# Performance work log

Measured on AMD Instinct MI355X. Metric: run time of the kernel, lower is better.

Reference implementation:

```python
"""One inference step of a 4-layer YOCO-style hybrid decoder trunk, run for a prompt group and a sample group that share every parameter.

Per-layer pattern (DEPTH=4): layers 0,1 use mixer A (chunked causal gMLP spatial gating); layers 2,3 use mixer B (sliding-window grouped-query attention with learned sinks and ALiBi). Both B layers read ONE shared K/V computed from the residual stream after layer 1.
Every layer: h = LN1(alpha*h + mixer(h)); h = LN2(alpha*h + PEER(h)); h = h + sigmoid(h Wg + bg) * (p[i] Wp).

Inputs:
  x_prompt (BATCH, SEQ, D_MODEL), x_sample (DEC_BATCH, DEC_SEQ, D_MODEL)
  cache_k_win, cache_v_win (DEC_BATCH, min(WINDOW, PAST_LEN), N_KV_HEADS, HEAD_DIM): last window rows of the shared K/V
  p_prompt (DEPTH, BATCH, SEQ, 256), p_sample (DEPTH, DEC_BATCH, DEC_SEQ, 256)
  weights (see setup_inputs)
Outputs (tuple):
  y_prompt (BATCH, SEQ, D_MODEL)
  y_sample (DEC_BATCH, DEC_SEQ, D_MODEL)
  new_k_win_prompt, new_v_win_prompt (BATCH, WINDOW, N_KV_HEADS, HEAD_DIM)
  new_k_win_sample, new_v_win_sample (DEC_BATCH, WINDOW, N_KV_HEADS, HEAD_DIM)  (rolled window buffers)
  new_sgu_v_sample (N_A_LAYERS, DEC_BATCH, DEC_SEQ, D_SGU): normalised v rows of the new chunk opened at PAST_LEN
"""
import jax, jax.numpy as jnp
from jax import lax

D_MODEL = 1024
BATCH = 2
SEQ = 8192
DEPTH = 4
DEC_BATCH = 128
DEC_SEQ = 8
PAST_LEN = 8192

N_A_LAYERS = DEPTH // 2
N_B_LAYERS = DEPTH - N_A_LAYERS
CHUNK = 128
D_SGU = 2 * D_MODEL
SGU_GROUPS = 8
SGU_GROUP_DIM = D_SGU // SGU_GROUPS
HEAD_DIM = 64
N_HEADS = D_MODEL // HEAD_DIM
N_KV_HEADS = max(1, N_HEADS // 8)
GROUP = N_HEADS // N_KV_HEADS
WINDOW = 128
PEER_HEADS = 8
N_KEYS = 128
N_EXPERTS = N_KEYS * N_KEYS
D_KEY = 256
PEER_TOPK = 16
PEER_BLOCK = 256
D_PLE = 256
DEEPNORM_ALPHA = (2.0 * DEPTH) ** 0.25
DEEPNORM_BETA = (8.0 * DEPTH) ** -0.25
LN_EPS = 1e-5


def layer_norm(x, g, b):
    xf = x.astype(jnp.float32)
    mu = jnp.mean(xf, -1, keepdims=True)
    var = jnp.mean(jnp.square(xf - mu), -1, keepdims=True)
    y = (xf - mu) * lax.rsqrt(var + LN_EPS)
    return (y * g.astype(jnp.float32) + b.astype(jnp.float32)).astype(x.dtype)


def alibi_slopes():
    s = [2.0 ** (-8.0 * (h + 1) / N_HEADS) for h in range(N_HEADS)]
    return jnp.asarray(s, jnp.float32).reshape(N_KV_HEADS, GROUP)


def sgu_mixer(x, w_in, b_in, ln_g, ln_b, w_s, b_s, w_out, b_out):
    """Causal chunked spatial gating. x: (B, L, D); chunks of CHUNK start at 128-aligned positions.
    Returns (mixer output (B, L, D), normalised v rows (B, L, D_SGU))."""
    bsz, L, _ = x.shape
    z = jax.nn.gelu(x @ w_in + b_in)
    u, v = jnp.split(z, 2, axis=-1)
    v = layer_norm(v, ln_g, ln_b)
    c = min(L, CHUNK)
    n = L // c
    mask = jnp.tril(jnp.ones((c, c), bool))
    ws = jnp.where(mask, w_s[:, :c, :c], 0.0)
    vc = v.reshape(bsz, n, c, SGU_GROUPS, SGU_GROUP_DIM)
    mixed = jnp.einsum('gts,bnsgc->bntgc', ws, vc) + b_s[:, :c].T[None, None, :, :, None]
    gated = u * mixed.reshape(bsz, L, D_SGU)
    return gated @ w_out + b_out, v


def shared_kv(h, w_kv):
    bsz, L, _ = h.shape
    kv = (h @ w_kv).reshape(bsz, L, 2, N_KV_HEADS, HEAD_DIM)
    return kv[:, :, 0], kv[:, :, 1]


def sink_softmax(s, mask, sinks):
    """s: (..., KV, G, Q, K) float32; sinks: (KV, G). Softmax with an extra per-head sink logit that is dropped."""
    s = jnp.where(mask, s, -jnp.inf)
    sink = sinks.astype(jnp.float32)[:, :, None, None]
    m = jnp.maximum(jnp.max(s, -1, keepdims=True), sink)
    p = jnp.exp(s - m)
    return p / (jnp.sum(p, -1, keepdims=True) + jnp.exp(sink - m))


def window_attn_prompt(x, k, v, w_q, sinks, w_o, slopes):
    """Banded sliding-window attention. x: (B,S,D); k,v: (B,S,KV,HD). Query block n reads key blocks n-1 and n."""
    bsz, S, _ = x.shape
    nb = S // WINDOW
    q = (x @ w_q).reshape(bsz, nb, WINDOW, N_KV_HEADS, GROUP, HEAD_DIM)
    kb = k.reshape(bsz, nb, WINDOW, N_KV_HEADS, HEAD_DIM)
    vb = v.reshape(bsz, nb, WINDOW, N_KV_HEADS, HEAD_DIM)
    pad = ((0, 0), (1, 0), (0, 0), (0, 0), (0, 0))
    kk = jnp.concatenate([jnp.pad(kb, pad)[:, :-1], kb], axis=2)
    vv = jnp.concatenate([jnp.pad(vb, pad)[:, :-1], vb], axis=2)
    s = jnp.einsum('bnqkgd,bnskd->bnkgqs', q, kk).astype(jnp.float32) * (HEAD_DIM ** -0.5)
    qi = jnp.arange(WINDOW)[:, None] + WINDOW
    kj = jnp.arange(2 * WINDOW)[None, :]
    dist = qi - kj
    blk = jnp.arange(nb)[:, None, None]
    valid = (dist >= 0) & (dist < WINDOW) & ((blk > 0) | (kj >= WINDOW))
    s = s - slopes[:, :, None, None] * dist.astype(jnp.float32)
    p = sink_softmax(s, valid[None, :, None, None], sinks)
    o = jnp.einsum('bnkgqs,bnskd->bnqkgd', p.astype(vv.dtype), vv)
    return o.reshape(bsz, S, N_HEADS * HEAD_DIM) @ w_o


def window_attn_sample(x, k_all, v_all, w_q, sinks, w_o, slopes):
    """x: (DB, L, D); k_all, v_all: (DB, Wc+L, KV, HD) = window buffer followed by the new rows."""
    bsz, L, _ = x.shape
    wc = k_all.shape[1] - L
    q = (x @ w_q).reshape(bsz, L, N_KV_HEADS, GROUP, HEAD_DIM)
    s = jnp.einsum('bqkgd,bskd->bkgqs', q, k_all).astype(jnp.float32) * (HEAD_DIM ** -0.5)
    dist = (jnp.arange(L)[:, None] + wc) - jnp.arange(wc + L)[None, :]
    valid = (dist >= 0) & (dist < WINDOW)
    s = s - slopes[:, :, None, None] * dist.astype(jnp.float32)
    p = sink_softmax(s, valid, sinks)
    o = jnp.einsum('bkgqs,bskd->bqkgd', p.astype(v_all.dtype), v_all)
    return o.reshape(bsz, L, N_HEADS * HEAD_DIM) @ w_o


def peer(x, w_q, subkeys, u_tab, v_tab):
    """Product-key retrieval over N_KEYS^2 single-neuron experts, PEER_HEADS heads, top-PEER_TOPK each."""
    shp = x.shape
    xt = x.reshape(-1, D_MODEL)
    T = xt.shape[0]
    blk = min(PEER_BLOCK, T)
    Tp = -(-T // blk) * blk
    xb = jnp.pad(xt, ((0, Tp - T), (0, 0))).reshape(Tp // blk, blk, D_MODEL)

    def one_block(xs):
        q = (xs @ w_q).reshape(blk, PEER_HEADS, 2, D_KEY // 2)
        s = jnp.einsum('thpc,pnc->thpn', q, subkeys).astype(jnp.float32)
        s1, i1 = lax.top_k(s[:, :, 0], PEER_TOPK)
        s2, i2 = lax.top_k(s[:, :, 1], PEER_TOPK)
        cand = (s1[..., :, None] + s2[..., None, :]).reshape(blk, PEER_HEADS, PEER_TOPK * PEER_TOPK)
        cidx = (i1[..., :, None] * N_KEYS + i2[..., None, :]).reshape(blk, PEER_HEADS, PEER_TOPK * PEER_TOPK)
        top_s, pos = lax.top_k(cand, PEER_TOPK)
        eidx = jnp.take_along_axis(cidx, pos, -1).reshape(blk, PEER_HEADS * PEER_TOPK)
        g = jax.nn.softmax(top_s, -1).reshape(blk, PEER_HEADS * PEER_TOPK)
        act = jax.nn.gelu(jnp.einsum('ted,td->te', u_tab[eidx], xs))
        return jnp.einsum('te,ted->td', g.astype(act.dtype) * act, v_tab[eidx])

    y = lax.map(one_block, xb)
    return y.reshape(Tp, D_MODEL)[:T].reshape(shp)


def setup_inputs(seed: int = 0) -> dict:
    key = jax.random.key(seed)
    ks = iter(jax.random.split(key, 48))

    def nrm(shape, scale):
        return jax.random.normal(next(ks), shape, jnp.float32) * scale

    wc = min(WINDOW, PAST_LEN)
    kvd = N_KV_HEADS * HEAD_DIM
    return {
        "x_prompt": nrm((BATCH, SEQ, D_MODEL), 1.0),
        "x_sample": nrm((DEC_BATCH, DEC_SEQ, D_MODEL), 1.0),
        "cache_k_win": nrm((DEC_BATCH, wc, N_KV_HEADS, HEAD_DIM), 1.0),
        "cache_v_win": nrm((DEC_BATCH, wc, N_KV_HEADS, HEAD_DIM), 1.0),
        "p_prompt": nrm((DEPTH, BATCH, SEQ, D_PLE), 1.0),
        "p_sample": nrm((DEPTH, DEC_BATCH, DEC_SEQ, D_PLE), 1.0),
        "ln1_g": 1.0 + nrm((DEPTH, D_MODEL), 0.02),
        "ln1_b": nrm((DEPTH, D_MODEL), 0.02),
        "ln2_g": 1.0 + nrm((DEPTH, D_MODEL), 0.02),
        "ln2_b": nrm((DEPTH, D_MODEL), 0.02),
        "sgu_w_in": nrm((N_A_LAYERS, D_MODEL, 2 * D_SGU), D_MODEL ** -0.5),
        "sgu_b_in": nrm((N_A_LAYERS, 2 * D_SGU), 0.02),
        "sgu_ln_g": 1.0 + nrm((N_A_LAYERS, D_SGU), 0.02),
        "sgu_ln_b": nrm((N_A_LAYERS, D_SGU), 0.02),
        "sgu_w_s": nrm((N_A_LAYERS, SGU_GROUPS, CHUNK, CHUNK), 0.5 * CHUNK ** -0.5),
        "sgu_b_s": 1.0 + nrm((N_A_LAYERS, SGU_GROUPS, CHUNK), 0.02),
        "sgu_w_out": nrm((N_A_LAYERS, D_SGU, D_MODEL), DEEPNORM_BETA * D_SGU ** -0.5),
        "sgu_b_out": nrm((N_A_LAYERS, D_MODEL), 0.02),
        "attn_w_kv": nrm((D_MODEL, 2 * kvd), D_MODEL ** -0.5),
        "attn_w_q": nrm((N_B_LAYERS, D_MODEL, N_HEADS * HEAD_DIM), D_MODEL ** -0.5),
        "attn_sinks": nrm((N_B_LAYERS, N_HEADS), 0.5),
        "attn_w_o": nrm((N_B_LAYERS, N_HEADS * HEAD_DIM, D_MODEL), DEEPNORM_BETA * (N_HEADS * HEAD_DIM) ** -0.5),
        "peer_w_q": nrm((DEPTH, D_MODEL, PEER_HEADS * D_KEY), D_MODEL ** -0.5),
        "peer_subkeys": nrm((DEPTH, 2, N_KEYS, D_KEY // 2), (D_KEY // 2) ** -0.5),
        "peer_u": nrm((DEPTH, N_EXPERTS, D_MODEL), D_MODEL ** -0.5),
        "peer_v": nrm((DEPTH, N_EXPERTS, D_MODEL), DEEPNORM_BETA * PEER_HEADS ** -0.5),
        "ple_w": nrm((DEPTH, D_PLE, D_MODEL), D_PLE ** -0.5),
        "ple_gate_w": nrm((DEPTH, D_MODEL, D_MODEL), D_MODEL ** -0.5),
        "ple_gate_b": nrm((DEPTH, D_MODEL), 0.02),
    }


def reference(x_prompt, x_sample, cache_k_win, cache_v_win, p_prompt, p_sample,
              ln1_g, ln1_b, ln2_g, ln2_b,
              sgu_w_in, sgu_b_in, sgu_ln_g, sgu_ln_b, sgu_w_s, sgu_b_s, sgu_w_out, sgu_b_out,
              attn_w_kv, attn_w_q, attn_sinks, attn_w_o,
              peer_w_q, peer_subkeys, peer_u, peer_v,
              ple_w, ple_gate_w, ple_gate_b):
    slopes = alibi_slopes()

    def channel_and_ple(h, p, i):
        h = layer_norm(DEEPNORM_ALPHA * h + peer(h, peer_w_q[i], peer_subkeys[i], peer_u[i], peer_v[i]),
                       ln2_g[i], ln2_b[i])
        gate = jax.nn.sigmoid(h @ ple_gate_w[i] + ple_gate_b[i])
        return h + gate * (p @ ple_w[i])

    hp, hs = x_prompt, x_sample
    sgu_rows = []
    kp = vp = k_all = v_all = None
    for i in range(DEPTH):
        if i < N_A_LAYERS:
            a_args = (sgu_w_in[i], sgu_b_in[i], sgu_ln_g[i], sgu_ln_b[i],
                      sgu_w_s[i], sgu_b_s[i], sgu_w_out[i], sgu_b_out[i])
            mp, _ = sgu_mixer(hp, *a_args)
            ms, v_rows = sgu_mixer(hs, *a_args)
            sgu_rows.append(v_rows)
        else:
            if i == N_A_LAYERS:
                kp, vp = shared_kv(hp, attn_w_kv)
                kn, vn = shared_kv(hs, attn_w_kv)
                k_all = jnp.concatenate([cache_k_win.astype(kn.dtype), kn], axis=1)
                v_all = jnp.concatenate([cache_v_win.astype(vn.dtype), vn], axis=1)
            j = i - N_A_LAYERS
            sinks = attn_sinks[j].reshape(N_KV_HEADS, GROUP)
            mp = window_attn_prompt(hp, kp, vp, attn_w_q[j], sinks, attn_w_o[j], slopes)
            ms = window_attn_sample(hs, k_all, v_all, attn_w_q[j], sinks, attn_w_o[j], slopes)
        hp = layer_norm(DEEPNORM_ALPHA * hp + mp, ln1_g[i], ln1_b[i])
        hs = layer_norm(DEEPNORM_ALPHA * hs + ms, ln1_g[i], ln1_b[i])
        hp = channel_and_ple(hp, p_prompt[i], i)
        hs = channel_and_ple(hs, p_sample[i], i)

    wc = cache_k_win.shape[1]
    new_k_win_prompt = kp[:, -WINDOW:]
    new_v_win_prompt = vp[:, -WINDOW:]
    new_k_win_sample = k_all[:, -wc:]
    new_v_win_sample = v_all[:, -wc:]
    new_sgu_v_sample = jnp.stack(sgu_rows, axis=0)
    return (hp, hs, new_k_win_prompt, new_v_win_prompt, new_k_win_sample, new_v_win_sample, new_sgu_v_sample)
```

## Files before the change

kernel.hip:

```cpp
#include <hip/hip_runtime.h>
#include <cstdio>
#include <cstdint>
namespace pg8 {
#define PG8_LAS __attribute__((address_space(3)))
typedef unsigned short bf16_t;
typedef short bf16x8 __attribute__((ext_vector_type(8)));
typedef float f32x4 __attribute__((ext_vector_type(4)));
typedef unsigned u32x4 __attribute__((ext_vector_type(4)));
constexpr int BM = 256, BK = 64, HALF = 128, HTB = HALF * BK * 2  , STAGE_BYTES = 8 * HTB, NXCD = 8, WGM = 8;

__host__ __device__ __forceinline__ int lds_byte(int r, int c) { const int st = (r >> 4) * 2 + (c >> 5), rr = r & 15, cc = c & 31, ob = rr * 64 + cc * 2; return st * 1024 + (ob ^ (((ob >> 9) & 1) << 5)); }
__host__ __device__ __forceinline__ void stage_rc(int b, int& R, int& C) { const int st = b / 1024, sb = b % 1024, swz = sb ^ (((sb >> 9) & 1) << 5); R = (st >> 1) * 16 + swz / 64; C = (st & 1) * 32 + (swz % 64) / 2; }
__host__ __device__ __forceinline__ int perm32(int rho) { const int n = rho >> 4, i = rho & 15; return 8 * (i >> 2) + 4 * n + (i & 3); }

struct Unit { int pm, pn, pb; };
struct Gemm { const bf16_t* A; const bf16_t* Bt; int M, N, K; };

struct StaticOrder {
    int nM, nN, nwg, G, c, mper;
    __host__ __device__ void init(int M, int N, int G_, int c_, int mper_ = 1 << 28) { nM = M / BM; nN = N / BM; nwg = nM * nN; G = G_; c = c_; mper = mper_; }
    __host__ __device__ bool next(int i, Unit& u) const {
        const long L = (long)i * G + c; if (L >= nwg) return false;
        int wgid = (int)L; { const int q = nwg / NXCD, r = nwg % NXCD, xcd = wgid % NXCD, off = wgid / NXCD; wgid = (xcd < r ? xcd * (q + 1) : r * (q + 1) + (xcd - r) * q) + off; }
        const int nig = WGM * nN, gid = wgid / nig, fm = gid * WGM, gsz = (nM - fm) < WGM ? (nM - fm) : WGM;
        u.pm = fm + ((wgid % nig) % gsz); u.pn = (wgid % nig) / gsz; u.pb = ((u.pm >= mper) + (u.pm >= 2 * mper) + (u.pm >= 3 * mper)) * nN + u.pn; return true;
    }
    __device__ __forceinline__ void a_ready(const Unit&) const {}
    __device__ __forceinline__ void done(const Unit&) const {}
};
__device__ __forceinline__ unsigned cvt_pk_bf16(float lo, float hi) { unsigned r; asm volatile("v_cvt_pk_bf16_f32 %0, %1, %2" : "=v"(r) : "v"(lo), "v"(hi)); return r; }
typedef float f32x2 __attribute__((ext_vector_type(2)));
template <class Epi, class Sched, bool ALIGN_EPI = false, bool SP2 = false>
__device__ __forceinline__ void gemm_phase(PG8_LAS unsigned char* lds, const Gemm g, const Sched& S, const Epi& E, int tid_in) {
    int tid_ = tid_in; asm volatile("" : "+v"(tid_));
    const int tid = tid_, wid = __builtin_amdgcn_readfirstlane(tid >> 6), lane = tid & 63, wr = wid >> 2, wc = wid & 3, fr = lane & 15, fq = lane >> 4;
    const int K = g.K, nt = K / BK;
    unsigned voffA[2], voffB[2];
#pragma unroll
    for (int i = 0; i < 2; ++i) { int R, C; stage_rc(tid * 16 + i * 8192, R, C); const int Rb = Epi::PERM ? ((R & ~31) + perm32(R & 31)) : R;
        voffA[i] = (unsigned)(R * K + C) * 2u; voffB[i] = (unsigned)(Rb * K + C) * 2u; }
    const size_t kstep = (size_t)(BK * 2);
    const size_t hstep = (size_t)HALF * K * 2;
    const size_t tstep = 2 * hstep;
    const unsigned ldsw = (unsigned)wid * 1024u;
    const int aoff = lds_byte(wr * 64 + fr, fq * 8), boff = lds_byte(wc * 32 + fr, fq * 8);
#define PG8_SA(b, h) (((b) * 2 + (h)) * HTB)
#define PG8_SB(b, h) ((4 + (b) * 2 + (h)) * HTB)
#define PG8_STAGE(bufoff, gbase, voff) do { _Pragma("unroll") for (int _i = 0; _i < 2; ++_i) \
        __builtin_amdgcn_global_load_lds((const unsigned*)((const char*)(gbase) + (voff)[_i]), (PG8_LAS unsigned*)(lds + (bufoff) + ldsw + _i * 8192), 16, 0, 0); } while (0)
#define PG8_LDA(dst, b, h) do { _Pragma("unroll") for (int m = 0; m < 4; ++m) _Pragma("unroll") for (int k = 0; k < 2; ++k) dst[m][k] = *(const PG8_LAS bf16x8*)(lds + PG8_SA(b, h) + aoff + m * 2048 + k * 1024); } while (0)
#define PG8_LDB(dst, b, h) do { _Pragma("unroll") for (int n = 0; n < 2; ++n) _Pragma("unroll") for (int k = 0; k < 2; ++k) dst[n][k] = *(const PG8_LAS bf16x8*)(lds + PG8_SB(b, h) + boff + n * 2048 + k * 1024); } while (0)
#define PG8_MMA(ai, bj, At, Bt) do { __builtin_amdgcn_s_setprio(1); _Pragma("unroll") for (int m = 0; m < 4; ++m) _Pragma("unroll") for (int n = 0; n < 2; ++n) _Pragma("unroll") for (int k = 0; k < 2; ++k) \
        acc[ai][bj][m][n] = __builtin_amdgcn_mfma_f32_16x16x32_bf16(Bt[n][k], At[m][k], acc[ai][bj][m][n], 0, 0, 0); __builtin_amdgcn_s_setprio(0); } while (0)
#define PG8_WAIT_V(n) asm volatile("s_waitcnt vmcnt(" #n ")" ::: "memory")
#define PG8_WAIT_L(n) asm volatile("s_waitcnt lgkmcnt(" #n ")" ::: "memory")
#define PG8_BAR __builtin_amdgcn_s_barrier()
#define PG8_SCHED __builtin_amdgcn_sched_barrier(0)
    Unit cur, nxt; int ui = 0;
    if (!S.next(0, cur)) return;
    f32x4 acc[2][2][4][2];
#pragma unroll
    for (int a = 0; a < 2; ++a)
#pragma unroll
        for (int b = 0; b < 2; ++b)
#pragma unroll
            for (int m = 0; m < 4; ++m)
#pragma unroll
                for (int n = 0; n < 2; ++n) acc[a][b][m][n] = (f32x4){0.f, 0.f, 0.f, 0.f};
    bf16x8 At[4][2], B0[2][2], B1[2][2];
    const char* cA = (const char*)g.A + (size_t)cur.pm * tstep; const char* cB = (const char*)g.Bt + (size_t)cur.pb * tstep;
    S.a_ready(cur);
    if constexpr (SP2) {
        PG8_STAGE(PG8_SB(0, 0), cB, voffB); PG8_STAGE(PG8_SB(0, 1), cB + hstep, voffB); PG8_STAGE(PG8_SA(0, 0), cA, voffA); PG8_STAGE(PG8_SA(0, 1), cA + hstep, voffA);
        if (wr == 1) PG8_BAR;
        PG8_WAIT_V(2); PG8_BAR;
        PG8_STAGE(PG8_SB(1, 0), cB + kstep, voffB); PG8_STAGE(PG8_SA(1, 0), cA + kstep, voffA); PG8_STAGE(PG8_SB(1, 1), cB + hstep + kstep, voffB);
        PG8_WAIT_V(6); PG8_BAR;
    } else {
        PG8_STAGE(PG8_SB(0, 0), cB, voffB); PG8_STAGE(PG8_SA(0, 0), cA, voffA); PG8_STAGE(PG8_SB(0, 1), cB + hstep, voffB); PG8_STAGE(PG8_SA(0, 1), cA + hstep, voffA);
        if (wr == 1) PG8_BAR;
        PG8_WAIT_V(4); PG8_BAR;
        PG8_STAGE(PG8_SB(1, 0), cB + kstep, voffB); PG8_STAGE(PG8_SA(1, 0), cA + kstep, voffA); PG8_STAGE(PG8_SB(1, 1), cB + hstep + kstep, voffB);
        PG8_WAIT_V(6); PG8_BAR;
    }
    for (;;) {
        const bool has_next = S.next(ui + 1, nxt);
        const char* nA = has_next ? (const char*)g.A + (size_t)nxt.pm * tstep : cA; const char* nB = has_next ? (const char*)g.Bt + (size_t)nxt.pb * tstep : cB;
        for (int t = 0; t < nt; t += 2) {
            const bool last = (t == nt - 2);
            const char* a1 = cA + (size_t)(t + 1) * kstep;
            const char* a2 = last ? nA : cA + (size_t)(t + 2) * kstep; const char* b2 = last ? nB : cB + (size_t)(t + 2) * kstep;
            const char* a3 = a2 + kstep; const char* b3 = b2 + kstep;
            if (last && has_next) S.a_ready(nxt);
            if constexpr (SP2) {
            PG8_LDB(B0, 0, 0); PG8_LDB(B1, 0, 1); PG8_SCHED; PG8_LDA(At, 0, 0); PG8_STAGE(PG8_SA(1, 1), a1 + hstep, voffA);
            PG8_WAIT_V(8); PG8_WAIT_L(0); PG8_BAR; PG8_MMA(0, 0, At, B0); PG8_MMA(0, 1, At, B1); PG8_BAR; PG8_SCHED;
            PG8_LDA(At, 0, 1); PG8_STAGE(PG8_SB(0, 0), b2, voffB); PG8_STAGE(PG8_SB(0, 1), b2 + hstep, voffB); PG8_STAGE(PG8_SA(0, 0), a2, voffA);
            PG8_WAIT_V(8); PG8_WAIT_L(0); PG8_BAR; PG8_MMA(1, 0, At, B0); PG8_MMA(1, 1, At, B1); PG8_BAR; PG8_SCHED;
            PG8_LDB(B0, 1, 0); PG8_LDB(B1, 1, 1); PG8_SCHED; PG8_LDA(At, 1, 0); PG8_STAGE(PG8_SA(0, 1), a2 + hstep, voffA);
            PG8_WAIT_V(8); PG8_WAIT_L(0); PG8_BAR; PG8_MMA(0, 0, At, B0); PG8_MMA(0, 1, At, B1); PG8_BAR; PG8_SCHED;
            PG8_LDA(At, 1, 1); PG8_STAGE(PG8_SB(1, 0), b3, voffB); PG8_STAGE(PG8_SB(1, 1), b3 + hstep, voffB); PG8_STAGE(PG8_SA(1, 0), a3, voffA);
            PG8_WAIT_V(8); PG8_WAIT_L(0); PG8_BAR; PG8_MMA(1, 0, At, B0); PG8_MMA(1, 1, At, B1); PG8_BAR; PG8_SCHED;
            } else {
            PG8_LDB(B0, 0, 0); PG8_SCHED; PG8_LDA(At, 0, 0); PG8_STAGE(PG8_SA(1, 1), a1 + hstep, voffA);
            PG8_WAIT_L(8); PG8_BAR; PG8_WAIT_L(0); PG8_MMA(0, 0, At, B0); PG8_BAR; PG8_SCHED;
            PG8_LDB(B1, 0, 1); PG8_STAGE(PG8_SB(0, 0), b2, voffB);
            PG8_BAR; PG8_WAIT_L(0); PG8_MMA(0, 1, At, B1); PG8_BAR;
            PG8_LDA(At, 0, 1); PG8_STAGE(PG8_SA(0, 0), a2, voffA);
            PG8_BAR; PG8_WAIT_L(0); PG8_MMA(1, 0, At, B0); PG8_BAR; PG8_SCHED;
            PG8_STAGE(PG8_SB(0, 1), b2 + hstep, voffB);
            PG8_WAIT_V(6); PG8_BAR; PG8_MMA(1, 1, At, B1); PG8_BAR;
            PG8_LDB(B0, 1, 0); PG8_SCHED; PG8_LDA(At, 1, 0); PG8_STAGE(PG8_SA(0, 1), a2 + hstep, voffA);
            PG8_WAIT_L(8); PG8_BAR; PG8_WAIT_L(0); PG8_MMA(0, 0, At, B0); PG8_BAR; PG8_SCHED;
            PG8_LDB(B1, 1, 1); PG8_STAGE(PG8_SB(1, 0), b3, voffB);
            PG8_BAR; PG8_WAIT_L(0); PG8_MMA(0, 1, At, B1); PG8_BAR;
            PG8_LDA(At, 1, 1); PG8_STAGE(PG8_SA(1, 0), a3, voffA);
            PG8_BAR; PG8_WAIT_L(0); PG8_MMA(1, 0, At, B0); PG8_BAR; PG8_SCHED;
            PG8_STAGE(PG8_SB(1, 1), b3 + hstep, voffB);
            PG8_WAIT_V(6); PG8_BAR; PG8_MMA(1, 1, At, B1); PG8_BAR;
            }
        }
        if constexpr (ALIGN_EPI) { if (wr == 0) PG8_BAR; }
        if constexpr (!Epi::AFTER_DRAIN) { E(acc, cur, wr, wc, fr, fq); S.done(cur); }
        if (!has_next) break;
#pragma unroll
        for (int a = 0; a < 2; ++a)
#pragma unroll
            for (int b = 0; b < 2; ++b)
#pragma unroll
                for (int m = 0; m < 4; ++m)
#pragma unroll
                    for (int n = 0; n < 2; ++n) acc[a][b][m][n] = (f32x4){0.f, 0.f, 0.f, 0.f};
        cur = nxt; cA = nA; cB = nB; ++ui;
        if constexpr (ALIGN_EPI) { if (wr == 1) PG8_BAR; }
    }
    PG8_WAIT_V(0);
    if constexpr (!ALIGN_EPI) { if (wr == 0) PG8_BAR; }
    PG8_BAR;
    if constexpr (Epi::AFTER_DRAIN) { E.fused(acc, cur, wr, wc, fr, fq, lds, wid, lane); S.done(cur); }
#undef PG8_SA
#undef PG8_SB
#undef PG8_STAGE
#undef PG8_LDA
#undef PG8_LDB
#undef PG8_MMA
#undef PG8_WAIT_V
#undef PG8_WAIT_L
#undef PG8_BAR
#undef PG8_SCHED
}
}

#ifndef MK_N_LAUNCHES
#define MK_N_LAUNCHES 1
#endif
constexpr int NWAVES = 8;
constexpr int TP = 16384, TS = 1024, T = TP + TS;
constexpr int D = 1024, DSGU = 2048, NEXP = 16384, DPLE = 256;
constexpr int NPHASE = 34;
constexpr float ALPHA = 1.681792830507429f;
constexpr float LN_EPS = 1e-5f;
constexpr size_t O_YP = 0, O_YS = 16777216, O_KP = 17825792, O_VP = 17858560, O_KS = 17891328, O_VS = 19988480, O_SGU = 22085632, O_END = 26279936;

constexpr size_t MiB = 1u << 20;
constexpr size_t WS_CTL = 0, CTL_ZERO_BYTES = 65536;
constexpr size_t WS_STATS = 925 * MiB;
constexpr size_t WS_WIN = 2 * MiB;
constexpr size_t WS_WOUT = 18 * MiB;
constexpr size_t WS_WQKV = 26 * MiB;
constexpr size_t WS_WQ1 = 29 * MiB;
constexpr size_t WS_WO = 31 * MiB;
constexpr size_t WS_WQK = 35 * MiB;
constexpr size_t WS_PLE = 51 * MiB;
constexpr size_t WS_GATE = 53 * MiB;
constexpr size_t WS_WSB = 61 * MiB;
constexpr size_t WS_PU = 64 * MiB;
constexpr size_t WS_PV = 192 * MiB;
constexpr size_t WS_PBF = 320 * MiB;
constexpr size_t WS_PP = 354 * MiB;
constexpr size_t WS_HF = 490 * MiB;
constexpr size_t WS_HB = 558 * MiB;
constexpr size_t WS_PRE = 592 * MiB;
constexpr size_t WS_Z = 660 * MiB;
constexpr size_t WS_SC = 660 * MiB;
constexpr size_t WS_GATED = 796 * MiB;
constexpr size_t WS_QB = 796 * MiB;
constexpr size_t WS_ATT = 830 * MiB;
constexpr size_t WS_EIDX = 864 * MiB;
constexpr size_t WS_GW = 873 * MiB;
constexpr size_t WS_KVB = 882 * MiB;
constexpr size_t WS_HB2 = 891 * MiB;
constexpr size_t WS_END = 930 * MiB;
constexpr int CW_BAR = 4096;

constexpr int RING_BYTES = 131072;
constexpr int LDSCTL_OFF = RING_BYTES, MISC_OFF = LDSCTL_OFF + 320;
constexpr int LDS_BYTES = 147456;

#define GAS __attribute__((address_space(1)))
#define LAS __attribute__((address_space(3)))
typedef unsigned short bf16;
typedef unsigned v4u __attribute__((ext_vector_type(4)));
typedef unsigned v2u __attribute__((ext_vector_type(2)));
typedef float f32x4 __attribute__((ext_vector_type(4)));
typedef float f32x2 __attribute__((ext_vector_type(2)));
typedef float f32x16 __attribute__((ext_vector_type(16)));
typedef short bf16x8 __attribute__((ext_vector_type(8)));
typedef short s16x4 __attribute__((ext_vector_type(4)));
typedef __bf16 bf16x2v __attribute__((ext_vector_type(2)));
typedef GAS unsigned gu32;
#define RLX_AGENT __ATOMIC_RELAXED, __HIP_MEMORY_SCOPE_AGENT
#define LDS_WAIT() asm volatile("s_waitcnt lgkmcnt(0)" ::: "memory")
#define VM_WAIT() asm volatile("s_waitcnt vmcnt(0)" ::: "memory")
__device__ __forceinline__ unsigned f2bf(float f) { unsigned u = __builtin_bit_cast(unsigned, f); return (u + 0x7fffu + ((u >> 16) & 1u)) >> 16; }
typedef __bf16 bf2v __attribute__((ext_vector_type(2)));
__device__ __forceinline__ unsigned pk2(float lo, float hi) { const bf2v v = {(__bf16)lo, (__bf16)hi}; return __builtin_bit_cast(unsigned, v); }
__device__ __forceinline__ float bflo(unsigned w) { return __builtin_bit_cast(float, w << 16); }
__device__ __forceinline__ float bfhi(unsigned w) { return __builtin_bit_cast(float, w & 0xffff0000u); }
__device__ __forceinline__ float bf2f(bf16 b) { return __builtin_bit_cast(float, ((unsigned)b) << 16); }
__device__ __forceinline__ float dot2_bf16(unsigned w, unsigned x, float acc) { return __builtin_amdgcn_fdot2_f32_bf16(__builtin_bit_cast(bf16x2v, w), __builtin_bit_cast(bf16x2v, x), acc, false); }
__device__ __forceinline__ float fexp2(float x) { return __builtin_amdgcn_exp2f(x); }
__device__ __forceinline__ float frcp(float x) { return __builtin_amdgcn_rcpf(x); }
__device__ __forceinline__ float gelu_tanh(float x) {
    const float t = x * (0.7978845608028654f + 0.035677408136300125f * x * x);
    return x * frcp(1.0f + fexp2(-2.8853900817779268f * t));
}
__device__ __forceinline__ float sigmoidf_(float x) { return frcp(1.0f + fexp2(-1.4426950408889634f * x)); }
__device__ __forceinline__ float row16_sum(float v) {
    v += __builtin_bit_cast(float, __builtin_amdgcn_update_dpp(0, __builtin_bit_cast(int, v), 0xB1, 0xF, 0xF, true));
    v += __builtin_bit_cast(float, __builtin_amdgcn_update_dpp(0, __builtin_bit_cast(int, v), 0x4E, 0xF, 0xF, true));
    v += __builtin_bit_cast(float, __builtin_amdgcn_update_dpp(0, __builtin_bit_cast(int, v), 0x141, 0xF, 0xF, true));
    v += __builtin_bit_cast(float, __builtin_amdgcn_update_dpp(0, __builtin_bit_cast(int, v), 0x140, 0xF, 0xF, true));
    return v;
}

__device__ __forceinline__ float bperm(int src_lane, float v) { return __builtin_bit_cast(float, __builtin_amdgcn_ds_bpermute(src_lane << 2, __builtin_bit_cast(int, v))); }
__device__ __forceinline__ float wave_sum(float v) {
    v = row16_sum(v);
    v += __builtin_bit_cast(float, __builtin_amdgcn_update_dpp(0, __builtin_bit_cast(int, v), 0x142, 0xA, 0xF, false));
    v += __builtin_bit_cast(float, __builtin_amdgcn_update_dpp(0, __builtin_bit_cast(int, v), 0x143, 0xC, 0xF, false));
    return __builtin_bit_cast(float, __builtin_amdgcn_readlane(__builtin_bit_cast(int, v), 63));
}
__device__ __forceinline__ float wave_max(float v) {
    const int ninf = (int)0xff800000u;
    v = fmaxf(v, __builtin_bit_cast(float, __builtin_amdgcn_update_dpp(ninf, __builtin_bit_cast(int, v), 0xB1, 0xF, 0xF, false)));
    v = fmaxf(v, __builtin_bit_cast(float, __builtin_amdgcn_update_dpp(ninf, __builtin_bit_cast(int, v), 0x4E, 0xF, 0xF, false)));
    v = fmaxf(v, __builtin_bit_cast(float, __builtin_amdgcn_update_dpp(ninf, __builtin_bit_cast(int, v), 0x141, 0xF, 0xF, false)));
    v = fmaxf(v, __builtin_bit_cast(float, __builtin_amdgcn_update_dpp(ninf, __builtin_bit_cast(int, v), 0x140, 0xF, 0xF, false)));
    v = fmaxf(v, __builtin_bit_cast(float, __builtin_amdgcn_update_dpp(ninf, __builtin_bit_cast(int, v), 0x142, 0xA, 0xF, false)));
    v = fmaxf(v, __builtin_bit_cast(float, __builtin_amdgcn_update_dpp(ninf, __builtin_bit_cast(int, v), 0x143, 0xC, 0xF, false)));
    return __builtin_bit_cast(float, __builtin_amdgcn_readlane(__builtin_bit_cast(int, v), 63));
}
#define XB_TMO      128
#define XB_XCNT(j)  (256  + 64 * (j))
#define XB_XSUB(j)  (1280 + 64 * (j))
#define XB_XGEN(j)  (2304 + 64 * (j))
#define XB_TOP      3328
#define XB_TOPGEN   3392
#define XCD_BAR_WORDS 3456
#define XB_SPIN_CAP (1u << 18)

__device__ __forceinline__ unsigned xb_ld(unsigned* p)              { return __hip_atomic_load(p, __ATOMIC_RELAXED, __HIP_MEMORY_SCOPE_AGENT); }
__device__ __forceinline__ unsigned xb_add(unsigned* p, unsigned v) { return __hip_atomic_fetch_add(p, v, __ATOMIC_RELAXED, __HIP_MEMORY_SCOPE_AGENT); }
__device__ __forceinline__ unsigned xb_xcc_id() { return (unsigned)__builtin_amdgcn_s_getreg((3 << 11) | 20) & 0xFu; }
#define XB_SPIN(cond, bar) do { unsigned _sp = 0; while (cond) { __builtin_amdgcn_s_sleep(1); \
    if ((++_sp & 255u) == 0u) { if (xb_ld(&(bar)[XB_TMO])) break; if (_sp > XB_SPIN_CAP) { atomicAdd(&(bar)[XB_TMO], 1u); break; } } } } while (0)

struct XcdBarrier {
    unsigned* bar; unsigned x;
    volatile LAS unsigned* st;
};

__device__ __forceinline__ XcdBarrier xcd_barrier_post(unsigned* bar, volatile LAS unsigned* st) {
    XcdBarrier b; b.bar = bar; b.x = xb_xcc_id(); b.st = st;
    if (threadIdx.x == 0) (void)xb_add(&bar[XB_XCNT(b.x)], 1u);
    return b;
}
__device__ __forceinline__ void xcd_barrier_complete(unsigned* bar, unsigned x, unsigned& nloc, unsigned& nx) {
    const unsigned G = gridDim.x * gridDim.y * gridDim.z;
    unsigned sum, cnt, mine, sp = 0u;
    for (;;) {
        sum = 0u; cnt = 0u; mine = 0u;
#pragma unroll
        for (unsigned j = 0; j < 16; ++j) { const unsigned c = xb_ld(&bar[XB_XCNT(j)]); sum += c; cnt += (c > 0u) ? 1u : 0u; mine = (j == x) ? c : mine; }
        if (sum == G) break;
        __builtin_amdgcn_s_sleep(1);
        if ((++sp & 255u) == 0u) { if (xb_ld(&bar[XB_TMO])) break; if (sp > XB_SPIN_CAP) { atomicAdd(&bar[XB_TMO], 1u); break; } }
    }
    nloc = mine > 0u ? mine : 1u; nx = cnt > 0u ? cnt : 1u;
}

__device__ __forceinline__ void xcd_barrier(const XcdBarrier& b, int tid) {
    asm volatile("s_waitcnt vmcnt(0)" ::: "memory");
    __syncthreads();
    if (tid == 0) {
        unsigned* bar = b.bar;
        __builtin_amdgcn_s_waitcnt(0);
        unsigned nloc = b.st[0], nx = b.st[1];
        if (nloc == 0u) { xcd_barrier_complete(bar, b.x, nloc, nx); b.st[0] = nloc; b.st[1] = nx; }
        const unsigned old = xb_add(&bar[XB_XSUB(b.x)], 1u);
        const unsigned gen = old / nloc;
        if (old + 1u == (gen + 1u) * nloc) {
            __builtin_amdgcn_fence(__ATOMIC_RELEASE, "agent");
            asm volatile("s_waitcnt vmcnt(0)" ::: "memory");
            const unsigned og = xb_add(&bar[XB_TOP], 1u);
            const unsigned tg = og / nx;
            if (og + 1u == (tg + 1u) * nx) xb_add(&bar[XB_TOPGEN], 1u);
            else XB_SPIN(xb_ld(&bar[XB_TOPGEN]) == tg, bar);
            __builtin_amdgcn_fence(__ATOMIC_ACQUIRE, "agent");
            xb_add(&bar[XB_XGEN(b.x)], 1u);
            asm volatile("s_waitcnt vmcnt(0)" ::: "memory");
        } else {
            XB_SPIN(xb_ld(&bar[XB_XGEN(b.x)]) == gen, bar);
            __builtin_amdgcn_fence(__ATOMIC_ACQUIRE, "agent");
            asm volatile("s_waitcnt vmcnt(0)" ::: "memory");
        }
    }
    __syncthreads();
}

struct Frame {
    LAS unsigned char* lds;
    volatile LAS unsigned* MISC;
    gu32* ctl;
    int tid, lane, wave, G, bx;
    float* out;
    unsigned char* ws;
};
#define IN_XP 0
#define IN_XS 1
#define IN_CK 2
#define IN_CV 3
#define IN_PPR 4
#define IN_PSA 5
#define IN_LN1G 6
#define IN_LN1B 7
#define IN_LN2G 8
#define IN_LN2B 9
#define IN_WIN 10
#define IN_BIN 11
#define IN_SLNG 12
#define IN_SLNB 13
#define IN_WS 14
#define IN_BS 15
#define IN_WOUT 16
#define IN_BOUT 17
#define IN_WKV 18
#define IN_WQ 19
#define IN_SINK 20
#define IN_WO 21
#define IN_PWQ 22
#define IN_SUBK 23
#define IN_PU 24
#define IN_PV 25
#define IN_PLEW 26
#define IN_GW 27
#define IN_GB 28

typedef const GAS float* CFPtr;
__device__ __forceinline__ const float* inp(int k) {
    const __attribute__((address_space(4))) CFPtr* ka = (const __attribute__((address_space(4))) CFPtr*)__builtin_amdgcn_kernarg_segment_ptr();
    asm volatile("" : "+s"(ka));
    return (const float*)ka[k];
}

using pg8::Unit;
typedef const f32x4 (&AccRef)[2][2][4][2];

struct EpiZ {
    static constexpr bool PERM = true, AFTER_DRAIN = false;
    bf16* Z; const float* bias; float* stats;
    __device__ __forceinline__ void operator()(AccRef acc, const Unit& u, int wr, int wc, int fr, int fq) const {
        asm volatile("" : "+v"(fr), "+v"(fq));
        const int row0 = u.pm * 256 + wr * 64 + fr, col0 = u.pn * 256 + wc * 32 + 8 * fq;
        const bool isv = u.pn >= 8;
        f32x4 bv[2][2];
#pragma unroll
        for (int bj = 0; bj < 2; ++bj)
#pragma unroll
            for (int n = 0; n < 2; ++n) bv[bj][n] = *(const f32x4*)(bias + col0 + bj * 128 + 4 * n);
#pragma unroll
        for (int ai = 0; ai < 2; ++ai)
#pragma unroll
            for (int m = 0; m < 4; ++m) {
                const int row = row0 + ai * 128 + m * 16;
                float s1 = 0.f, s2 = 0.f;
#pragma unroll
                for (int bj = 0; bj < 2; ++bj) {
                    f32x4 v0 = acc[ai][bj][m][0] + bv[bj][0], v1 = acc[ai][bj][m][1] + bv[bj][1];
#pragma unroll
                    for (int e = 0; e < 4; ++e) { v0[e] = gelu_tanh(v0[e]); v1[e] = gelu_tanh(v1[e]); }
                    v4u w; w.x = pk2(v0[0], v0[1]); w.y = pk2(v0[2], v0[3]); w.z = pk2(v1[0], v1[1]); w.w = pk2(v1[2], v1[3]);
                    *(v4u*)(Z + (size_t)row * 4096 + col0 + bj * 128) = w;
                    const float r0 = bflo(w.x), r1 = bfhi(w.x), r2 = bflo(w.y), r3 = bfhi(w.y), r4 = bflo(w.z), r5 = bfhi(w.z), r6 = bflo(w.w), r7 = bfhi(w.w);
                    s1 += ((r0 + r1) + (r2 + r3)) + ((r4 + r5) + (r6 + r7));
                    s2 += ((r0 * r0 + r1 * r1) + (r2 * r2 + r3 * r3)) + ((r4 * r4 + r5 * r5) + (r6 * r6 + r7 * r7));
                }
                if (isv) {
                    const int ln = fq * 16 + fr;
                    s1 += bperm(ln ^ 16, s1); s1 += bperm(ln ^ 32, s1);
                    s2 += bperm(ln ^ 16, s2); s2 += bperm(ln ^ 32, s2);
                    if (fq == 0) *(f32x2*)(stats + ((size_t)row * 32 + (u.pn - 8) * 4 + wc) * 2) = (f32x2){s1, s2};
                }
            }
    }
};

struct EpiPre {
    static constexpr bool PERM = false, AFTER_DRAIN = false;
    bf16* pre; const bf16* hin; const float* bias;
    __device__ __forceinline__ void apply4(int row, int col, f32x4 a) const {
        const size_t o = (size_t)row * D + col;
        const f32x4 bv = bias ? *(const f32x4*)(bias + col) : (f32x4){0.f, 0.f, 0.f, 0.f};
        const v2u hw = *(const v2u*)(hin + o); const f32x4 h = (f32x4){bflo(hw.x), bfhi(hw.x), bflo(hw.y), bfhi(hw.y)};
        { const f32x4 r = h * ALPHA + a + bv; v2u w; w.x = pk2(r[0], r[1]); w.y = pk2(r[2], r[3]); *(v2u*)(pre + o) = w; }
    }
    __device__ __forceinline__ void operator()(AccRef acc, const Unit& u, int wr, int wc, int fr, int fq) const {
        asm volatile("" : "+v"(fr), "+v"(fq));
        const int row0 = u.pm * 256 + wr * 64 + fr, col0 = u.pn * 256 + wc * 32 + 4 * fq;
        f32x4 bv[2][2];
#pragma unroll
        for (int bj = 0; bj < 2; ++bj)
#pragma unroll
            for (int n = 0; n < 2; ++n) bv[bj][n] = bias ? *(const f32x4*)(bias + col0 + bj * 128 + n * 16) : (f32x4){0.f, 0.f, 0.f, 0.f};
#pragma unroll
        for (int ai = 0; ai < 2; ++ai) {
            v2u hq[4][2][2];
#pragma unroll
            for (int m = 0; m < 4; ++m)
#pragma unroll
                for (int bj = 0; bj < 2; ++bj)
#pragma unroll
                    for (int n = 0; n < 2; ++n) hq[m][bj][n] = *(const v2u*)(hin + (size_t)(row0 + ai * 128 + m * 16) * D + col0 + bj * 128 + n * 16);
#pragma unroll
            for (int m = 0; m < 4; ++m) {
                const size_t ro = (size_t)(row0 + ai * 128 + m * 16) * D + col0;
#pragma unroll
                for (int bj = 0; bj < 2; ++bj)
#pragma unroll
                    for (int n = 0; n < 2; ++n) {
                        const v2u hw = hq[m][bj][n]; const f32x4 h = (f32x4){bflo(hw.x), bfhi(hw.x), bflo(hw.y), bfhi(hw.y)};
                        { const f32x4 r = h * ALPHA + acc[ai][bj][m][n] + bv[bj][n]; v2u w; w.x = pk2(r[0], r[1]); w.y = pk2(r[2], r[3]); *(v2u*)(pre + ro + bj * 128 + n * 16) = w; }
                    }
            }
        }
    }
};

struct EpiF32 {
    static constexpr bool PERM = false, AFTER_DRAIN = false;
    unsigned* C; int ldc;
    __device__ __forceinline__ void operator()(AccRef acc, const Unit& u, int wr, int wc, int fr, int fq) const {
        asm volatile("" : "+v"(fr), "+v"(fq));
        const int row0 = u.pm * 128 + wr * 64 + fr, col0 = u.pn * 256 + wc * 32 + 4 * fq;
#pragma unroll
        for (int m = 0; m < 4; ++m) {
            unsigned* rowp = C + (size_t)(row0 + m * 16) * ldc + col0;
#pragma unroll
            for (int bj = 0; bj < 2; ++bj)
#pragma unroll
                for (int n = 0; n < 2; ++n) {
                    const f32x4 a0 = acc[0][bj][m][n], a1 = acc[1][bj][m][n];
                    *(v4u*)(rowp + bj * 128 + n * 16) = (v4u){pk2(a0[0], a1[0]), pk2(a0[1], a1[1]), pk2(a0[2], a1[2]), pk2(a0[3], a1[3])};
                }
        }
    }
};

struct EpiBf {
    static constexpr bool PERM = true, AFTER_DRAIN = false;
    bf16* O; int ldc;
    __device__ __forceinline__ void apply4(int row, int col, f32x4 a) const { v2u w; w.x = pk2(a[0], a[1]); w.y = pk2(a[2], a[3]); *(v2u*)(O + (size_t)row * ldc + col) = w; }
    __device__ __forceinline__ void operator()(AccRef acc, const Unit& u, int wr, int wc, int fr, int fq) const {
        asm volatile("" : "+v"(fr), "+v"(fq));
        const int row0 = u.pm * 256 + wr * 64 + fr, col0 = u.pn * 256 + wc * 32 + 8 * fq;
#pragma unroll
        for (int ai = 0; ai < 2; ++ai)
#pragma unroll
            for (int m = 0; m < 4; ++m) {
                bf16* rowp = O + (size_t)(row0 + ai * 128 + m * 16) * ldc + col0;
#pragma unroll
                for (int bj = 0; bj < 2; ++bj) {
                    const f32x4 v0 = acc[ai][bj][m][0], v1 = acc[ai][bj][m][1];
                    v4u w; w.x = pk2(v0[0], v0[1]); w.y = pk2(v0[2], v0[3]); w.z = pk2(v1[0], v1[1]); w.w = pk2(v1[2], v1[3]);
                    *(v4u*)(rowp + bj * 128) = w;
                }
            }
    }
};

struct EpiGate {
    static constexpr bool PERM = false, AFTER_DRAIN = false;
    const bf16* hin; bf16* hb; const bf16* pp; const float* gb; float* yout;
    __device__ __forceinline__ void apply4(int row, int col, f32x4 acc4) const {
        const size_t o = (size_t)row * D + col;
        const v2u hw = *(const v2u*)(hin + o); const f32x4 h = (f32x4){bflo(hw.x), bfhi(hw.x), bflo(hw.y), bfhi(hw.y)}; const v2u pw = *(const v2u*)(pp + o); const f32x4 a = acc4 + *(const f32x4*)(gb + col);
        f32x4 r;
        r[0] = h[0] + sigmoidf_(a[0]) * bflo(pw.x); r[1] = h[1] + sigmoidf_(a[1]) * bfhi(pw.x);
        r[2] = h[2] + sigmoidf_(a[2]) * bflo(pw.y); r[3] = h[3] + sigmoidf_(a[3]) * bfhi(pw.y);
        if (yout) { *(f32x4*)(yout + o) = r; }
        else { v2u w; w.x = pk2(r[0], r[1]); w.y = pk2(r[2], r[3]); *(v2u*)(hb + o) = w; }
    }
    __device__ __forceinline__ void operator()(AccRef acc, const Unit& u, int wr, int wc, int fr, int fq) const {
        asm volatile("" : "+v"(fr), "+v"(fq));
        const int row0 = u.pm * 256 + wr * 64 + fr, col0 = u.pn * 256 + wc * 32 + 4 * fq;
        f32x4 bv[2][2];
#pragma unroll
        for (int bj = 0; bj < 2; ++bj)
#pragma unroll
            for (int n = 0; n < 2; ++n) bv[bj][n] = *(const f32x4*)(gb + col0 + bj * 128 + n * 16);
#pragma unroll
        for (int ai = 0; ai < 2; ++ai) {
            v2u hq[4][2][2], pq[4][2][2];
#pragma unroll
            for (int m = 0; m < 4; ++m)
#pragma unroll
                for (int bj = 0; bj < 2; ++bj)
#pragma unroll
                    for (int n = 0; n < 2; ++n) { const size_t o = (size_t)(row0 + ai * 128 + m * 16) * D + col0 + bj * 128 + n * 16; hq[m][bj][n] = *(const v2u*)(hin + o); pq[m][bj][n] = *(const v2u*)(pp + o); }
#pragma unroll
            for (int m = 0; m < 4; ++m) {
                const size_t ro = (size_t)(row0 + ai * 128 + m * 16) * D + col0;
#pragma unroll
                for (int bj = 0; bj < 2; ++bj)
#pragma unroll
                    for (int n = 0; n < 2; ++n) {
                        const size_t o = ro + bj * 128 + n * 16;
                        const v2u hw = hq[m][bj][n]; const f32x4 h = (f32x4){bflo(hw.x), bfhi(hw.x), bflo(hw.y), bfhi(hw.y)};
                        const v2u pw = pq[m][bj][n];
                        const f32x4 a = acc[ai][bj][m][n] + bv[bj][n];
                        f32x4 r;
                        r[0] = h[0] + sigmoidf_(a[0]) * bflo(pw.x); r[1] = h[1] + sigmoidf_(a[1]) * bfhi(pw.x);
                        r[2] = h[2] + sigmoidf_(a[2]) * bflo(pw.y); r[3] = h[3] + sigmoidf_(a[3]) * bfhi(pw.y);
                        if (yout) { *(f32x4*)(yout + o) = r; }
                        else { v2u w; w.x = pk2(r[0], r[1]); w.y = pk2(r[2], r[3]); *(v2u*)(hb + o) = w; }
                    }
            }
        }
    }
};

struct EpiQKV {
    static constexpr bool PERM = true, AFTER_DRAIN = false;
    bf16* qb; bf16* kvb; float* out;
    __device__ __forceinline__ void apply4(int row, int col, f32x4 a) const {
        v2u w; w.x = pk2(a[0], a[1]); w.y = pk2(a[2], a[3]); *(v2u*)(qb + (size_t)row * D + col) = w;
    }
    __device__ __forceinline__ void operator()(AccRef acc, const Unit& u, int wr, int wc, int fr, int fq) const {
        asm volatile("" : "+v"(fr), "+v"(fq));
        const int row0 = u.pm * 256 + wr * 64 + fr, cl = wc * 32 + 8 * fq;
        const bool iskv = u.pn >= 4;
#pragma unroll
        for (int ai = 0; ai < 2; ++ai)
#pragma unroll
            for (int m = 0; m < 4; ++m) {
                const int row = row0 + ai * 128 + m * 16;
#pragma unroll
                for (int bj = 0; bj < 2; ++bj) {
                    const f32x4 v0 = acc[ai][bj][m][0], v1 = acc[ai][bj][m][1];
                    v4u w; w.x = pk2(v0[0], v0[1]); w.y = pk2(v0[2], v0[3]); w.z = pk2(v1[0], v1[1]); w.w = pk2(v1[2], v1[3]);
                    const int c = cl + bj * 128;
                    if (!iskv) { *(v4u*)(qb + (size_t)row * D + u.pn * 256 + c) = w; }
                    else {
                        *(v4u*)(kvb + (size_t)row * 256 + c) = w;
                        long widx = -1;
                        size_t base = 0;
                        if (row < TP) { const int s = row & 8191; if (s >= 8064) { widx = (long)(row >> 13) * 128 + (s - 8064); base = (bj == 0) ? O_KP : O_VP; } }
                        else { const int r = row - TP; widx = (long)(r >> 3) * 128 + 120 + (r & 7); base = (bj == 0) ? O_KS : O_VS; }
                        if (widx >= 0) { float* o = out + base + (size_t)widx * 128 + cl; *(f32x4*)o = v0; *(f32x4*)(o + 4) = v1; }
                    }
                }
            }
    }
};

template <class Epi>
__device__ __forceinline__ void sgemm64(Frame& F, const bf16* A, const bf16* Bt, int row_base, int nrt, int nct, int K, const Epi& E) {
    constexpr int PS = 68;
    LAS float* part = (LAS float*)F.lds;
    const int lane = F.lane, fr = lane & 15, fq = lane >> 4, wk = F.wave & 3, wm = F.wave >> 2, kper = K / 4;
    for (int tile = F.bx; tile < nrt * nct; tile += F.G) {
        const int rt = tile / nct, ct = tile % nct, r0 = row_base + rt * 64, c0 = ct * 64;
        f32x4 acc[2][4];
#pragma unroll
        for (int mt = 0; mt < 2; ++mt)
#pragma unroll
            for (int nt = 0; nt < 4; ++nt) acc[mt][nt] = (f32x4){0.f, 0.f, 0.f, 0.f};
        const bf16* Ap = A + (size_t)(r0 + wm * 32 + fr) * K + wk * kper + fq * 8;
        const bf16* Bp = Bt + (size_t)(c0 + fr) * K + wk * kper + fq * 8;
#pragma unroll 4
        for (int ks = 0; ks < kper / 32; ++ks) {
            bf16x8 af[2], bfr[4];
#pragma unroll
            for (int mt = 0; mt < 2; ++mt) af[mt] = *(const bf16x8*)(Ap + (size_t)mt * 16 * K + ks * 32);
#pragma unroll
            for (int nt = 0; nt < 4; ++nt) bfr[nt] = *(const bf16x8*)(Bp + (size_t)nt * 16 * K + ks * 32);
#pragma unroll
            for (int mt = 0; mt < 2; ++mt)
#pragma unroll
                for (int nt = 0; nt < 4; ++nt) acc[mt][nt] = __builtin_amdgcn_mfma_f32_16x16x32_bf16(bfr[nt], af[mt], acc[mt][nt], 0, 0, 0);
        }
#pragma unroll
        for (int mt = 0; mt < 2; ++mt)
#pragma unroll
            for (int nt = 0; nt < 4; ++nt) *(LAS f32x4*)(part + (size_t)((wk * 64 + wm * 32 + mt * 16 + fr) * PS + nt * 16 + 4 * fq)) = acc[mt][nt];
        __syncthreads();
        {
            const int row = F.tid >> 3, cg = (F.tid & 7) * 8;
            f32x4 s0 = (f32x4){0.f, 0.f, 0.f, 0.f}, s1 = (f32x4){0.f, 0.f, 0.f, 0.f};
#pragma unroll
            for (int w = 0; w < 4; ++w) { s0 += *(const LAS f32x4*)(part + (size_t)((w * 64 + row) * PS + cg)); s1 += *(const LAS f32x4*)(part + (size_t)((w * 64 + row) * PS + cg + 4)); }
            E.apply4(r0 + row, c0 + cg, s0); E.apply4(r0 + row, c0 + cg + 4, s1);
        }
        __syncthreads();
    }
}

__device__ __forceinline__ void p0_transpose_item(const float* W, int K, int N, bf16* WT, int row_off, LAS float* scr, int item, int lane) {
    const int nblk = N / 32, kb = item / nblk, nb = item % nblk, k0 = 64 * kb, n0 = 32 * nb;
    f32x4 tv[8];
#pragma unroll
    for (int i = 0; i < 8; ++i) { const int kk = 8 * i + (lane >> 3); tv[i] = *(const f32x4*)(W + (size_t)(k0 + kk) * N + n0 + (lane & 7) * 4); }
#pragma unroll
    for (int i = 0; i < 8; ++i) { const int kk = 8 * i + (lane >> 3); LAS float* d = scr + kk * 33 + (lane & 7) * 4; d[0] = tv[i][0]; d[1] = tv[i][1]; d[2] = tv[i][2]; d[3] = tv[i][3]; }
    LDS_WAIT(); asm volatile("" ::: "memory");
    const int c = lane & 7;
#pragma unroll
    for (int j = 0; j < 4; ++j) { const int n = (lane >> 3) + 8 * j; const LAS float* s = scr + (8 * c) * 33 + n;
        v4u o; o.x = pk2(s[0 * 33], s[1 * 33]); o.y = pk2(s[2 * 33], s[3 * 33]); o.z = pk2(s[4 * 33], s[5 * 33]); o.w = pk2(s[6 * 33], s[7 * 33]);
        *(v4u*)(WT + (size_t)(row_off + n0 + n) * K + k0 + 8 * c) = o; }
    LDS_WAIT(); asm volatile("" ::: "memory");
}
__device__ __forceinline__ void p0_cvt(const float* src, bf16* dst, size_t n8, size_t gt, size_t ngt) {
    for (size_t i = gt; i < n8; i += 4 * ngt) {
        f32x4 a[4], b[4];
#pragma unroll
        for (int r = 0; r < 4; ++r) { const size_t j = (i + r * ngt < n8) ? i + r * ngt : i; a[r] = *(const f32x4*)(src + j * 8); b[r] = *(const f32x4*)(src + j * 8 + 4); }
#pragma unroll
        for (int r = 0; r < 4; ++r) {
            if (i + r * ngt < n8) {
                v4u w; w.x = pk2(a[r][0], a[r][1]); w.y = pk2(a[r][2], a[r][3]); w.z = pk2(b[r][0], b[r][1]); w.w = pk2(b[r][2], b[r][3]);
                *(v4u*)(dst + (i + r * ngt) * 8) = w;
            }
        }
    }
}
__device__ __forceinline__ void p0_cvt8(const float* src, unsigned char* dst, size_t n16, float scale, size_t gt, size_t ngt) {
    for (size_t i = gt; i < n16; i += 4 * ngt) {
        f32x4 a[4][4];
#pragma unroll
        for (int r = 0; r < 4; ++r) { const size_t j = (i + r * ngt < n16) ? i + r * ngt : i;
#pragma unroll
            for (int c = 0; c < 4; ++c) a[r][c] = *(const f32x4*)(src + j * 16 + 4 * c); }
#pragma unroll
        for (int r = 0; r < 4; ++r) {
            if (i + r * ngt < n16) {
                v4u w;
#pragma unroll
                for (int c = 0; c < 4; ++c) {
                    const f32x4 q = a[r][c] * scale;
                    int x = __builtin_amdgcn_cvt_pk_fp8_f32(q[0], q[1], 0, false);
                    x = __builtin_amdgcn_cvt_pk_fp8_f32(q[2], q[3], x, true);
                    w[c] = (unsigned)x;
                }
                *(v4u*)(dst + (i + r * ngt) * 16) = w;
            }
        }
    }
}
__device__ __forceinline__ void table_filler(Frame& F, int layer, int which, int nwg) {
    const int rem = nwg % F.G;
    int k = F.bx, n = F.G;
    if (rem) { if (F.bx < rem) return; k = F.bx - rem; n = F.G - rem; }
    const float* src = inp(which ? IN_PV : IN_PU) + (size_t)layer * NEXP * D;
    unsigned char* dst = (unsigned char*)(F.ws + (which ? WS_PV : WS_PU)) + (size_t)layer * NEXP * D;
    p0_cvt8(src, dst, (size_t)NEXP * D / 16, which ? 16.f : 64.f, (size_t)k * 512 + F.tid, (size_t)n * 512);
}
__device__ __forceinline__ void phase_prologue(Frame& F) {
    unsigned char* ws = F.ws;
    const int gw = F.bx * NWAVES + F.wave, NGW = F.G * NWAVES;
    const size_t gt = (size_t)F.bx * 512 + F.tid, ngt = (size_t)F.G * 512;
    LAS float* scr = (LAS float*)(F.lds + F.wave * 16384);
    {
        constexpr int I_WIN = (1024 / 64) * (4096 / 32), I_WOUT = (2048 / 64) * (1024 / 32), I_SQ = (1024 / 64) * (1024 / 32), I_KV = (1024 / 64) * (256 / 32), I_PLE = (256 / 64) * (1024 / 32);
        constexpr int NIT = 2 * I_WIN + 2 * I_WOUT + 2 * I_SQ + I_KV + 2 * I_SQ + 4 * I_PLE + 4 * I_SQ;
        for (int it = gw; it < NIT; it += NGW) {
            int r = it;
            if (r < 2 * I_WIN) { const int l = r / I_WIN; p0_transpose_item(inp(IN_WIN) + (size_t)l * 1024 * 4096, 1024, 4096, (bf16*)(ws + WS_WIN) + (size_t)l * 4096 * 1024, 0, scr, r % I_WIN, F.lane); continue; } r -= 2 * I_WIN;
            if (r < 2 * I_WOUT) { const int l = r / I_WOUT; p0_transpose_item(inp(IN_WOUT) + (size_t)l * 2048 * 1024, 2048, 1024, (bf16*)(ws + WS_WOUT) + (size_t)l * 1024 * 2048, 0, scr, r % I_WOUT, F.lane); continue; } r -= 2 * I_WOUT;
            if (r < I_SQ) { p0_transpose_item(inp(IN_WQ), 1024, 1024, (bf16*)(ws + WS_WQKV), 0, scr, r, F.lane); continue; } r -= I_SQ;
            if (r < I_SQ) { p0_transpose_item(inp(IN_WQ) + (size_t)1024 * 1024, 1024, 1024, (bf16*)(ws + WS_WQ1), 0, scr, r, F.lane); continue; } r -= I_SQ;
            if (r < I_KV) { p0_transpose_item(inp(IN_WKV), 1024, 256, (bf16*)(ws + WS_WQKV), 1024, scr, r, F.lane); continue; } r -= I_KV;
            if (r < 2 * I_SQ) { const int l = r / I_SQ; p0_transpose_item(inp(IN_WO) + (size_t)l * 1024 * 1024, 1024, 1024, (bf16*)(ws + WS_WO) + (size_t)l * 1024 * 1024, 0, scr, r % I_SQ, F.lane); continue; } r -= 2 * I_SQ;
            if (r < 4 * I_PLE) { const int l = r / I_PLE; p0_transpose_item(inp(IN_PLEW) + (size_t)l * 256 * 1024, 256, 1024, (bf16*)(ws + WS_PLE) + (size_t)l * 1024 * 256, 0, scr, r % I_PLE, F.lane); continue; } r -= 4 * I_PLE;
            { const int l = r / I_SQ; p0_transpose_item(inp(IN_GW) + (size_t)l * 1024 * 1024, 1024, 1024, (bf16*)(ws + WS_GATE) + (size_t)l * 1024 * 1024, 0, scr, r % I_SQ, F.lane); }
        }
    }
    __syncthreads();
    {
        LAS float* sk = (LAS float*)F.lds;
        LAS float* wq = (LAS float*)(F.lds + 128 * 132 * 4);
        for (int it = F.bx; it < 1024; it += F.G) {
            const int l = it >> 8, hp = (it >> 4) & 15, dc = it & 15, p = hp & 1;
            const float* skg = inp(IN_SUBK) + ((size_t)(l * 2 + p) * 128) * 128;
            const float* wqg = inp(IN_PWQ) + (size_t)l * 1024 * 2048 + (size_t)(dc * 64) * 2048 + hp * 128;
            for (int i = F.tid; i < 128 * 32; i += 512) *(LAS f32x4*)(sk + (i >> 5) * 132 + (i & 31) * 4) = *(const f32x4*)(skg + (size_t)i * 4);
            for (int i = F.tid; i < 64 * 32; i += 512) *(LAS f32x4*)(wq + (i >> 5) * 132 + (i & 31) * 4) = *(const f32x4*)(wqg + (size_t)(i >> 5) * 2048 + (i & 31) * 4);
            __syncthreads();
            const int ng = F.tid & 31, dg = F.tid >> 5;
            float a[4][4];
#pragma unroll
            for (int ni = 0; ni < 4; ++ni)
#pragma unroll
                for (int di = 0; di < 4; ++di) a[ni][di] = 0.f;
            for (int c4 = 0; c4 < 32; ++c4) {
                f32x4 sv[4], wv[4];
#pragma unroll
                for (int ni = 0; ni < 4; ++ni) sv[ni] = *(const LAS f32x4*)(sk + (ng + 32 * ni) * 132 + 4 * c4);
#pragma unroll
                for (int di = 0; di < 4; ++di) wv[di] = *(const LAS f32x4*)(wq + (4 * dg + di) * 132 + 4 * c4);
#pragma unroll
                for (int ni = 0; ni < 4; ++ni)
#pragma unroll
                    for (int di = 0; di < 4; ++di)
                        a[ni][di] += (sv[ni][0] * wv[di][0] + sv[ni][1] * wv[di][1]) + (sv[ni][2] * wv[di][2] + sv[ni][3] * wv[di][3]);
            }
#pragma unroll
            for (int ni = 0; ni < 4; ++ni) {
                bf16* o = (bf16*)(ws + WS_WQK) + ((size_t)l * 2048 + hp * 128 + ng + 32 * ni) * 1024 + dc * 64 + 4 * dg;
                v2u w0; w0.x = pk2(a[ni][0], a[ni][1]); w0.y = pk2(a[ni][2], a[ni][3]);
                *(v2u*)o = w0;
            }
            __syncthreads();
        }
    }
    for (int l = 0; l < 4; ++l) {
        p0_cvt(inp(IN_PPR) + (size_t)l * TP * DPLE, (bf16*)(ws + WS_PBF) + (size_t)l * T * DPLE, (size_t)TP * DPLE / 8, gt, ngt);
        p0_cvt(inp(IN_PSA) + (size_t)l * TS * DPLE, (bf16*)(ws + WS_PBF) + ((size_t)l * T + TP) * DPLE, (size_t)TS * DPLE / 8, gt, ngt);
    }
    {
        bf16* hb = (bf16*)(ws + WS_HB);
        for (size_t i0 = gt; i0 < (size_t)T * D / 8; i0 += 4 * ngt) {
            f32x4 a[4], b[4];
#pragma unroll
            for (int r = 0; r < 4; ++r) { const size_t i = (i0 + r * ngt < (size_t)T * D / 8) ? i0 + r * ngt : i0;
                const float* src = (i < (size_t)TP * D / 8) ? inp(IN_XP) + i * 8 : inp(IN_XS) + (i * 8 - (size_t)TP * D);
                a[r] = *(const f32x4*)src; b[r] = *(const f32x4*)(src + 4); }
#pragma unroll
            for (int r = 0; r < 4; ++r) { const size_t i = i0 + r * ngt;
                if (i < (size_t)T * D / 8) {
                    v4u w; w.x = pk2(a[r][0], a[r][1]); w.y = pk2(a[r][2], a[r][3]); w.z = pk2(b[r][0], b[r][1]); w.w = pk2(b[r][2], b[r][3]);
                    *(v4u*)(hb + i * 8) = w;
                } }
        }
    }
    {
        bf16* wsb = (bf16*)(ws + WS_WSB);
        for (size_t i = gt; i < (size_t)2 * 2 * 8 * 128 * 128; i += ngt) {
            const int s = (int)(i & 127), t = (int)((i >> 7) & 127), g = (int)((i >> 14) & 7), var = (int)((i >> 17) & 1), l = (int)(i >> 18);
            const float* w = inp(IN_WS) + ((size_t)(l * 8 + g) * 128) * 128;
            float v;
            if (var == 0) v = (s <= t) ? w[t * 128 + s] : 0.f;
            else v = ((t >> 3) == (s >> 3) && (s & 7) <= (t & 7)) ? w[(t & 7) * 128 + (s & 7)] : 0.f;
            wsb[i] = (bf16)f2bf(v);
        }
    }
    for (size_t i = gt; i < (size_t)128 * 120 * 128 / 4; i += ngt) {
        const size_t e = i * 4, db = e / (120 * 128), rem = e % (120 * 128);
        *(f32x4*)(F.out + O_KS + db * 128 * 128 + rem) = *(const f32x4*)(inp(IN_CK) + db * 128 * 128 + 8 * 128 + rem);
        *(f32x4*)(F.out + O_VS + db * 128 * 128 + rem) = *(const f32x4*)(inp(IN_CV) + db * 128 * 128 + 8 * 128 + rem);
    }
}

__device__ __forceinline__ void phase_spatial(Frame& F, int layer) {
    unsigned char* ws = F.ws;
    const bf16* Z = (const bf16*)(ws + WS_Z);
    const float* stats = (const float*)(ws + WS_STATS);
    const float* lng = inp(IN_SLNG) + layer * DSGU; const float* lnb = inp(IN_SLNB) + layer * DSGU;
    const float* bs = inp(IN_BS) + layer * 8 * 128;
    const bf16* wsb = (const bf16*)(ws + WS_WSB) + (size_t)layer * 2 * 8 * 128 * 128;
    bf16* gated = (bf16*)(ws + WS_GATED);
    float* osgu = F.out + O_SGU + (size_t)layer * TS * DSGU;
    constexpr int VS = 576, WSS = 272;
    LAS unsigned char* Wl = F.lds + 128 * VS + 1024;
    LAS f32x2* sttab = (LAS f32x2*)(F.lds + 128 * VS);
    const int lane = F.lane, w = F.wave, fr = lane & 15, fq = lane >> 4, q4 = (lane & 15) >> 2, p4 = lane & 3;
    int wvar = -1;
    for (int unit = F.bx; unit < 136 * 8; unit += F.G) {
        const int mt = unit >> 3, g = unit & 7, tok0 = mt * 128; const bool samp = mt >= 128;
        f32x4 pr[4];
#pragma unroll
        for (int k = 0; k < 4; ++k) pr[k] = *(const f32x4*)(stats + (size_t)(tok0 + (F.tid >> 2)) * 64 + (F.tid & 3) * 16 + 4 * k);
        v4u raw[8];
#pragma unroll
        for (int i = 0; i < 8; ++i) { const int id = F.tid + 512 * i, s = id >> 5, ch = id & 31; raw[i] = *(const v4u*)(Z + (size_t)(tok0 + s) * 4096 + 2048 + g * 256 + ch * 8); }
        v4u uu[8];
#pragma unroll
        for (int tt = 0; tt < 8; ++tt) uu[tt] = *(const v4u*)(Z + (size_t)(tok0 + 16 * tt + fr) * 4096 + g * 256 + 32 * w + 8 * fq);
        if (wvar != (samp ? 8 : 0) + g) {
            wvar = (samp ? 8 : 0) + g;
            const bf16* wg = wsb + ((size_t)wvar * 128) * 128;
#pragma unroll
            for (int i = 0; i < 4; ++i) { const int id = F.tid + 512 * i, r = id >> 4, ch = id & 15; *(LAS v4u*)(Wl + r * WSS + ch * 16) = *(const v4u*)(wg + (size_t)r * 128 + ch * 8); }
        }
        {
            float s1 = 0.f, s2 = 0.f;
#pragma unroll
            for (int k = 0; k < 4; ++k) { s1 += pr[k][0]; s2 += pr[k][1]; s1 += pr[k][2]; s2 += pr[k][3]; }
            s1 += __builtin_bit_cast(float, __builtin_amdgcn_update_dpp(0, __builtin_bit_cast(int, s1), 0xB1, 0xF, 0xF, true));
            s2 += __builtin_bit_cast(float, __builtin_amdgcn_update_dpp(0, __builtin_bit_cast(int, s2), 0xB1, 0xF, 0xF, true));
            s1 += __builtin_bit_cast(float, __builtin_amdgcn_update_dpp(0, __builtin_bit_cast(int, s1), 0x4E, 0xF, 0xF, true));
            s2 += __builtin_bit_cast(float, __builtin_amdgcn_update_dpp(0, __builtin_bit_cast(int, s2), 0x4E, 0xF, 0xF, true));
            const float mean = s1 * (1.f / DSGU), var = fmaxf(s2 * (1.f / DSGU) - mean * mean, 0.f);
            if ((F.tid & 3) == 0) sttab[F.tid >> 2] = (f32x2){mean, __builtin_amdgcn_rsqf(var + LN_EPS)};
        }
        __syncthreads();
#pragma unroll
        for (int i = 0; i < 8; ++i) {
            const int id = F.tid + 512 * i, s = id >> 5, ch = id & 31, tok = tok0 + s, col = g * 256 + ch * 8;
            const f32x2 st = sttab[s];
            const float mean = st.x, rstd = st.y;
            const f32x4 g0 = *(const f32x4*)(lng + col), g1 = *(const f32x4*)(lng + col + 4), b0 = *(const f32x4*)(lnb + col), b1 = *(const f32x4*)(lnb + col + 4);
            f32x4 y0, y1;
            y0[0] = (bflo(raw[i].x) - mean) * rstd * g0[0] + b0[0]; y0[1] = (bfhi(raw[i].x) - mean) * rstd * g0[1] + b0[1];
            y0[2] = (bflo(raw[i].y) - mean) * rstd * g0[2] + b0[2]; y0[3] = (bfhi(raw[i].y) - mean) * rstd * g0[3] + b0[3];
            y1[0] = (bflo(raw[i].z) - mean) * rstd * g1[0] + b1[0]; y1[1] = (bfhi(raw[i].z) - mean) * rstd * g1[1] + b1[1];
            y1[2] = (bflo(raw[i].w) - mean) * rstd * g1[2] + b1[2]; y1[3] = (bfhi(raw[i].w) - mean) * rstd * g1[3] + b1[3];
            v4u o; o.x = pk2(y0[0], y0[1]); o.y = pk2(y0[2], y0[3]); o.z = pk2(y1[0], y1[1]); o.w = pk2(y1[2], y1[3]);
            *(LAS v4u*)(F.lds + s * VS + ch * 16) = o;
            if (samp) { float* op = osgu + (size_t)(tok - TP) * DSGU + col; *(f32x4*)op = y0; *(f32x4*)(op + 4) = y1; }
        }
        __syncthreads();
        f32x4 acc[8][2];
#pragma unroll
        for (int tt = 0; tt < 8; ++tt) { acc[tt][0] = (f32x4){0.f, 0.f, 0.f, 0.f}; acc[tt][1] = (f32x4){0.f, 0.f, 0.f, 0.f}; }
        const unsigned vbase = (unsigned)(uintptr_t)(F.lds) + (unsigned)((8 * fq + q4) * VS + (32 * w + 8 * p4) * 2);
#pragma unroll
        for (int ks = 0; ks < 4; ++ks) {
            s16x4 lo0, hi0, lo1, hi1;
            const unsigned a0 = vbase + ks * 32 * VS;
            asm volatile("ds_read_b64_tr_b16 %0, %4\n\tds_read_b64_tr_b16 %1, %4 offset:2304\n\tds_read_b64_tr_b16 %2, %4 offset:8\n\tds_read_b64_tr_b16 %3, %4 offset:2312\n\ts_waitcnt lgkmcnt(0)"
                         : "=&v"(lo0), "=&v"(hi0), "=&v"(lo1), "=&v"(hi1) : "v"(a0) : "memory");
            const bf16x8 vf0 = (bf16x8){lo0[0], lo0[1], lo0[2], lo0[3], hi0[0], hi0[1], hi0[2], hi0[3]};
            const bf16x8 vf1 = (bf16x8){lo1[0], lo1[1], lo1[2], lo1[3], hi1[0], hi1[1], hi1[2], hi1[3]};
#pragma unroll
            for (int tt = 0; tt < 8; ++tt) {
                if (16 * tt + 15 >= 32 * ks) {
                    const bf16x8 wf = *(const LAS bf16x8*)(Wl + (16 * tt + fr) * WSS + (32 * ks + 8 * fq) * 2);
                    acc[tt][0] = __builtin_amdgcn_mfma_f32_16x16x32_bf16(vf0, wf, acc[tt][0], 0, 0, 0);
                    acc[tt][1] = __builtin_amdgcn_mfma_f32_16x16x32_bf16(vf1, wf, acc[tt][1], 0, 0, 0);
                }
            }
        }
#pragma unroll
        for (int tt = 0; tt < 8; ++tt) {
            const int t = 16 * tt + fr, tok = tok0 + t;
            const float bias = bs[g * 128 + (samp ? (t & 7) : t)];
            const size_t col = (size_t)g * 256 + 32 * w + 8 * fq;
            v4u o;
            o.x = pk2(bflo(uu[tt].x) * (acc[tt][0][0] + bias), bfhi(uu[tt].x) * (acc[tt][0][1] + bias));
            o.y = pk2(bflo(uu[tt].y) * (acc[tt][0][2] + bias), bfhi(uu[tt].y) * (acc[tt][0][3] + bias));
            o.z = pk2(bflo(uu[tt].z) * (acc[tt][1][0] + bias), bfhi(uu[tt].z) * (acc[tt][1][1] + bias));
            o.w = pk2(bflo(uu[tt].w) * (acc[tt][1][2] + bias), bfhi(uu[tt].w) * (acc[tt][1][3] + bias));
            *(v4u*)(gated + (size_t)tok * DSGU + col) = o;
        }
        __syncthreads();
    }
}

__device__ __forceinline__ void phase_ln1(Frame& F, int layer, bf16* hb) {
    unsigned char* ws = F.ws;
    const bf16* pre = (const bf16*)(ws + WS_PRE);
    const float* gg = inp(IN_LN1G) + layer * D; const float* bb = inp(IN_LN1B) + layer * D;
    const int gw = F.bx * NWAVES + F.wave, NGW = F.G * NWAVES, lane = F.lane;
    f32x4 gv[4], bv[4];
#pragma unroll
    for (int j = 0; j < 4; ++j) { gv[j] = *(const f32x4*)(gg + 4 * lane + 256 * j); bv[j] = *(const f32x4*)(bb + 4 * lane + 256 * j); }
    for (int m0 = gw; m0 < T; m0 += 9 * NGW) {
        f32x4 v[9][4];
#pragma unroll
        for (int r = 0; r < 9; ++r) { const int m = (m0 + r * NGW < T) ? m0 + r * NGW : m0;
#pragma unroll
            for (int j = 0; j < 4; ++j) { const v2u pw = *(const v2u*)(pre + (size_t)m * D + 4 * lane + 256 * j); v[r][j] = (f32x4){bflo(pw.x), bfhi(pw.x), bflo(pw.y), bfhi(pw.y)}; } }
#pragma unroll
        for (int r = 0; r < 9; ++r) {
            const int m = m0 + r * NGW;
            float s = 0.f;
#pragma unroll
            for (int j = 0; j < 4; ++j) s += (v[r][j][0] + v[r][j][1]) + (v[r][j][2] + v[r][j][3]);
            const float mean = wave_sum(s) * (1.f / D); float s2 = 0.f;
#pragma unroll
            for (int j = 0; j < 4; ++j) { v[r][j] = v[r][j] - mean; s2 += (v[r][j][0] * v[r][j][0] + v[r][j][1] * v[r][j][1]) + (v[r][j][2] * v[r][j][2] + v[r][j][3] * v[r][j][3]); }
            const float rstd = __builtin_amdgcn_rsqf(wave_sum(s2) * (1.f / D) + LN_EPS);
            if (m < T) {
#pragma unroll
                for (int j = 0; j < 4; ++j) {
                    const f32x4 y = v[r][j] * rstd * gv[j] + bv[j];
                    v2u o; o.x = pk2(y[0], y[1]); o.y = pk2(y[2], y[3]);
                    *(v2u*)(hb + (size_t)m * D + 4 * lane + 256 * j) = o;
                }
            }
        }
    }
}

__device__ __forceinline__ unsigned f2key(float s) { const unsigned u = __builtin_bit_cast(unsigned, s); return (u & 0x80000000u) ? ~u : (u | 0x80000000u); }
__device__ __forceinline__ float key2f(unsigned k, unsigned mask) { const unsigned u = (k & 0x80000000u) ? (k & 0x7fffffffu) : ~k; return __builtin_bit_cast(float, u & ~mask); }
__device__ __forceinline__ void ce_desc(unsigned& x, unsigned& y) { const unsigned hi = x > y ? x : y, lo = x > y ? y : x; x = hi; y = lo; }
__device__ __forceinline__ void sort16(unsigned (&a)[16]) {
#pragma unroll
    for (int k = 2; k <= 16; k <<= 1)
#pragma unroll
        for (int j = k >> 1; j > 0; j >>= 1)
#pragma unroll
            for (int i = 0; i < 16; ++i) { const int l = i ^ j; if (l > i) { if ((i & k) == 0) ce_desc(a[i], a[l]); else ce_desc(a[l], a[i]); } }
}
__device__ __forceinline__ void merge16(unsigned (&top)[16], const unsigned (&g)[16]) {
#pragma unroll
    for (int i = 0; i < 16; ++i) top[i] = top[i] > g[15 - i] ? top[i] : g[15 - i];
#pragma unroll
    for (int j = 8; j > 0; j >>= 1)
#pragma unroll
        for (int i = 0; i < 16; ++i) { const int l = i ^ j; if (l > i) ce_desc(top[i], top[l]); }
}
__device__ __forceinline__ void top16_of_128(const unsigned* sp, int p, unsigned (&top)[16]) {
    unsigned nx[16];
#pragma unroll
    for (int i = 0; i < 16; ++i) nx[i] = sp[(size_t)i * T];
#pragma unroll 1
    for (int grp = 0; grp < 8; ++grp) {
        unsigned g[16];
#pragma unroll
        for (int i = 0; i < 16; ++i) g[i] = (f2key(p ? bfhi(nx[i]) : bflo(nx[i])) & ~127u) | (unsigned)(127 - (grp * 16 + i));
        if (grp < 7) {
#pragma unroll
            for (int i = 0; i < 16; ++i) nx[i] = sp[(size_t)((grp + 1) * 16 + i) * T];
        }
        sort16(g);
        if (grp == 0) {
#pragma unroll
            for (int i = 0; i < 16; ++i) top[i] = g[i];
        } else merge16(top, g);
    }
}
__device__ __forceinline__ void top16x2_of_128(const unsigned* sp, unsigned (&t1)[16], unsigned (&t2)[16]) {
    unsigned nx[16];
#pragma unroll
    for (int i = 0; i < 16; ++i) nx[i] = sp[(size_t)i * T];
#pragma unroll 1
    for (int grp = 0; grp < 8; ++grp) {
        unsigned g1[16], g2[16];
#pragma unroll
        for (int i = 0; i < 16; ++i) { const unsigned ix = (unsigned)(127 - (grp * 16 + i)); g1[i] = (f2key(bflo(nx[i])) & ~127u) | ix; g2[i] = (f2key(bfhi(nx[i])) & ~127u) | ix; }
        if (grp < 7) {
#pragma unroll
            for (int i = 0; i < 16; ++i) nx[i] = sp[(size_t)((grp + 1) * 16 + i) * T];
        }
        sort16(g1); sort16(g2);
        if (grp == 0) {
#pragma unroll
            for (int i = 0; i < 16; ++i) { t1[i] = g1[i]; t2[i] = g2[i]; }
        } else { merge16(t1, g1); merge16(t2, g2); }
    }
}
__device__ __forceinline__ void phase_topk(Frame& F) {
    unsigned char* ws = F.ws;
    const unsigned* SC = (const unsigned*)(ws + WS_SC);
    int* eidx = (int*)(ws + WS_EIDX); float* gwt = (float*)(ws + WS_GW);
    LAS unsigned char* ib = F.lds + F.tid * 32;
    const int tpb = (T + F.G - 1) / F.G, t0 = F.bx * tpb, cnt = (T - t0) < tpb ? (T - t0 > 0 ? T - t0 : 0) : tpb;
    const int nit = cnt * 8, left = nit > 512 ? nit - 512 : 0;
    const bool pairs = left > 0 && left <= 256;
    for (int rnd = 0; rnd < 2; ++rnd) {
        int it; bool act, wr; int pp = 0;
        if (rnd == 0) { it = F.tid; act = it < nit; wr = act; }
        else if (pairs) { it = 512 + (F.tid >> 1); pp = F.tid & 1; act = (F.tid >> 1) < left; wr = act && pp == 0; }
        else { it = 512 + F.tid; act = it < nit; wr = act; }
        if (rnd == 1 && left == 0) break;
        if (__builtin_amdgcn_readfirstlane(__ballot(act) == 0ull ? 1 : 0)) continue;
        const int itc = act ? it : 0;
        const int h = itc / cnt, t = t0 + itc % cnt;
        unsigned l1[16], l2[16];
        if (rnd == 1 && pairs) {
            top16_of_128(SC + (size_t)(h * 128) * T + t, pp, l1);
#pragma unroll
            for (int i = 0; i < 16; ++i) l2[i] = (unsigned)__builtin_amdgcn_update_dpp(0, (int)l1[i], 0xB1, 0xF, 0xF, true);
            if (pp) {
#pragma unroll
                for (int i = 0; i < 16; ++i) { const unsigned x = l1[i]; l1[i] = l2[i]; l2[i] = x; }
            }
        } else {
            top16x2_of_128(SC + (size_t)(h * 128) * T + t, l1, l2);
        }
        float v1[16], v2[16];
#pragma unroll
        for (int i = 0; i < 16; ++i) { v1[i] = key2f(l1[i], 127u); v2[i] = key2f(l2[i], 127u); ib[i] = (unsigned char)(127u - (l1[i] & 127u)); ib[16 + i] = (unsigned char)(127u - (l2[i] & 127u)); }
        unsigned c[4][16];
        {
            int k = 0;
#pragma unroll
            for (int a = 0; a < 16; ++a)
#pragma unroll
                for (int b = 0; b < 16; ++b)
                    if ((a + 1) * (b + 1) <= 16) { c[k >> 4][k & 15] = (f2key(v1[a] + v2[b]) & ~255u) | (unsigned)(255 - (16 * a + b)); ++k; }
#pragma unroll
            for (; k < 64; ++k) c[k >> 4][k & 15] = 0u;
        }
        sort16(c[0]); sort16(c[1]); sort16(c[2]); sort16(c[3]);
        merge16(c[0], c[1]); merge16(c[0], c[2]); merge16(c[0], c[3]);
        float e[16], sum = 0.f; const float mx = key2f(c[0][0], 255u);
#pragma unroll
        for (int i = 0; i < 16; ++i) { e[i] = fexp2((key2f(c[0][i], 255u) - mx) * 1.4426950408889634f); sum += e[i]; }
        const float inv = 1.0f / sum;
        int* eo = eidx + (size_t)t * 128 + h * 16; float* go = gwt + (size_t)t * 128 + h * 16;
        LDS_WAIT();
#pragma unroll
        for (int i = 0; i < 16; ++i) {
            const unsigned ab = 255u - (c[0][i] & 255u);
            const int i1 = ib[ab >> 4], i2 = ib[16 + (ab & 15u)];
            if (wr) { eo[i] = i1 * 128 + i2; go[i] = e[i] * inv; }
        }
        LDS_WAIT();
    }
}

constexpr float PU_SCALE = 64.f, PV_SCALE = 16.f, Y_AK = 4.f;
typedef _Float16 h2v __attribute__((ext_vector_type(2)));
constexpr int G_NR = 64, G_SH = 8;
typedef unsigned u2v __attribute__((ext_vector_type(2)));
__device__ __forceinline__ float reduce4(float p0, float p1, float p2, float p3) {
    const u2v r01 = __builtin_amdgcn_permlane32_swap(__builtin_bit_cast(unsigned, p0), __builtin_bit_cast(unsigned, p1), false, false);
    const u2v r23 = __builtin_amdgcn_permlane32_swap(__builtin_bit_cast(unsigned, p2), __builtin_bit_cast(unsigned, p3), false, false);
    const unsigned a0 = r01.x, a1 = r01.y, b0 = r23.x, b1 = r23.y;
    const float s01 = __builtin_bit_cast(float, a0) + __builtin_bit_cast(float, a1), s23 = __builtin_bit_cast(float, b0) + __builtin_bit_cast(float, b1);
    const u2v q = __builtin_amdgcn_permlane16_swap(__builtin_bit_cast(unsigned, s01), __builtin_bit_cast(unsigned, s23), false, false);
    const unsigned q0 = q.x, q1 = q.y;
    return row16_sum(__builtin_bit_cast(float, q0) + __builtin_bit_cast(float, q1));
}
__device__ __forceinline__ void gsort2(unsigned& ka0, unsigned& kb0, unsigned& ka1, unsigned& kb1, int lane) {
#pragma unroll
    for (int k = 2; k <= 128; k <<= 1)
#pragma unroll
        for (int j = k >> 1; j > 0; j >>= 1)
#pragma unroll
            for (int s = 0; s < 2; ++s) {
                unsigned& ka = s ? ka1 : ka0; unsigned& kb = s ? kb1 : kb0;
                if (j == 64) { const unsigned lo = ka < kb ? ka : kb, hi = ka < kb ? kb : ka; ka = lo; kb = hi; }
                else {
                    const unsigned pa = (unsigned)__builtin_amdgcn_ds_bpermute((lane ^ j) << 2, (int)ka), pb = (unsigned)__builtin_amdgcn_ds_bpermute((lane ^ j) << 2, (int)kb);
                    const bool lower = (lane & j) == 0;
                    const bool upa = (k >= 128) ? true : ((lane & k) == 0);
                    const bool upb = (k >= 128) ? true : ((k == 64) ? false : ((lane & k) == 0));
                    const unsigned mna = ka < pa ? ka : pa, mxa = ka < pa ? pa : ka;
                    const unsigned mnb = kb < pb ? kb : pb, mxb = kb < pb ? pb : kb;
                    ka = (upa == lower) ? mna : mxa; kb = (upb == lower) ? mnb : mxb;
                }
            }
}
__device__ __forceinline__ void gsort4(unsigned (&ka_)[4], unsigned (&kb_)[4], int lane) {
#pragma unroll
    for (int k = 2; k <= 128; k <<= 1)
#pragma unroll
        for (int j = k >> 1; j > 0; j >>= 1) {
            if (j == 64) {
#pragma unroll
                for (int s = 0; s < 4; ++s) { const unsigned lo = ka_[s] < kb_[s] ? ka_[s] : kb_[s], hi = ka_[s] < kb_[s] ? kb_[s] : ka_[s]; ka_[s] = lo; kb_[s] = hi; }
            } else {
                unsigned pa[4], pb[4];
#pragma unroll
                for (int s = 0; s < 4; ++s) { pa[s] = (unsigned)__builtin_amdgcn_ds_bpermute((lane ^ j) << 2, (int)ka_[s]); pb[s] = (unsigned)__builtin_amdgcn_ds_bpermute((lane ^ j) << 2, (int)kb_[s]); }
                const bool lower = (lane & j) == 0;
                const bool upa = (k >= 128) ? true : ((lane & k) == 0);
                const bool upb = (k >= 128) ? true : ((k == 64) ? false : ((lane & k) == 0));
#pragma unroll
                for (int s = 0; s < 4; ++s) {
                    const unsigned mna = ka_[s] < pa[s] ? ka_[s] : pa[s], mxa = ka_[s] < pa[s] ? pa[s] : ka_[s];
                    const unsigned mnb = kb_[s] < pb[s] ? kb_[s] : pb[s], mxb = kb_[s] < pb[s] ? pb[s] : kb_[s];
                    ka_[s] = (upa == lower) ? mna : mxa; kb_[s] = (upb == lower) ? mnb : mxb;
                }
            }
        }
}
constexpr int GNS = 4;
__device__ __forceinline__ void phase_gather(Frame& F, int layer, bf16* hb, bool dry = false) {
    unsigned char* ws = F.ws;
    const int* eidx = (const int*)(ws + WS_EIDX); const float* gwt = (const float*)(ws + WS_GW);
    const float* g2 = inp(IN_LN2G) + layer * D; const float* b2 = inp(IN_LN2B) + layer * D;
    const int tpb = (T + F.G - 1) / F.G, t0 = F.bx * tpb, cnt = (T - t0) < tpb ? (T - t0 > 0 ? T - t0 : 0) : tpb;
    const int lane = F.lane;
    const __amdgpu_buffer_rsrc_t srdU = __builtin_amdgcn_make_buffer_rsrc((void*)(ws + WS_PU + (size_t)layer * NEXP * D), (short)0, NEXP * D, 0x00020000);
    const __amdgpu_buffer_rsrc_t srdV = __builtin_amdgcn_make_buffer_rsrc((void*)(ws + WS_PV + (size_t)layer * NEXP * D), (short)0, NEXP * D, 0x00020000);
    const unsigned l16 = (unsigned)lane * 16u;
    const bool dg = (lane >> 4) == ((lane & 15) >> 2);
    const int ridx = (int)(reduce4(1.f / 64.f, 2.f / 64.f, 3.f / 64.f, 4.f / 64.f) + 0.5f) - 1;
    const int pos0 = __builtin_ctzll(__ballot(ridx == 0)), pos1 = __builtin_ctzll(__ballot(ridx == 1)), pos2 = __builtin_ctzll(__ballot(ridx == 2)), pos3 = __builtin_ctzll(__ballot(ridx == 3));
    const int npass = ((cnt + NWAVES - 1) / NWAVES + GNS - 1) / GNS;
#pragma unroll 1
    for (int pass = 0; pass < npass; ++pass) {
        long xq[GNS][2]; h2v yh[GNS][8];
        unsigned ka[GNS], kb[GNS]; float ga[GNS], gb[GNS]; int tk[GNS];
        int nv = 0;
#pragma unroll
        for (int s = 0; s < GNS; ++s) {
            const int tt = F.wave + NWAVES * (GNS * pass + s);
            const bool ok = tt < cnt; const int t = ok ? t0 + tt : t0;
            tk[s] = ok ? t : -1; nv += ok ? 1 : 0;
            {
                const v4u x0 = *(const v4u*)(hb + (size_t)t * D + lane * 16), x1 = *(const v4u*)(hb + (size_t)t * D + lane * 16 + 8);
                int q0 = __builtin_amdgcn_cvt_pk_fp8_f32(bflo(x0.x), bfhi(x0.x), 0, false); q0 = __builtin_amdgcn_cvt_pk_fp8_f32(bflo(x0.y), bfhi(x0.y), q0, true);
                int q1 = __builtin_amdgcn_cvt_pk_fp8_f32(bflo(x0.z), bfhi(x0.z), 0, false); q1 = __builtin_amdgcn_cvt_pk_fp8_f32(bflo(x0.w), bfhi(x0.w), q1, true);
                int q2 = __builtin_amdgcn_cvt_pk_fp8_f32(bflo(x1.x), bfhi(x1.x), 0, false); q2 = __builtin_amdgcn_cvt_pk_fp8_f32(bflo(x1.y), bfhi(x1.y), q2, true);
                int q3 = __builtin_amdgcn_cvt_pk_fp8_f32(bflo(x1.z), bfhi(x1.z), 0, false); q3 = __builtin_amdgcn_cvt_pk_fp8_f32(bflo(x1.w), bfhi(x1.w), q3, true);
                xq[s][0] = (long)(((unsigned long long)(unsigned)q1 << 32) | (unsigned)q0); xq[s][1] = (long)(((unsigned long long)(unsigned)q3 << 32) | (unsigned)q2);
#pragma unroll
                for (int p = 0; p < 8; ++p) yh[s][p] = (h2v){(_Float16)0.f, (_Float16)0.f};
            }
            ka[s] = ((unsigned)eidx[(size_t)t * 128 + lane] << 7) | (unsigned)lane;
            kb[s] = ((unsigned)eidx[(size_t)t * 128 + 64 + lane] << 7) | (unsigned)(64 + lane);
            ga[s] = gwt[(size_t)t * 128 + lane]; gb[s] = gwt[(size_t)t * 128 + 64 + lane];
        }
        nv = __builtin_amdgcn_readfirstlane(nv);
        if (nv > 2) gsort4(ka, kb, lane); else if (nv > 0) gsort2(ka[0], kb[0], ka[1], kb[1], lane);
#pragma unroll
        for (int z = 0; z < GNS; ++z) {
            if (z < nv) {
                const int ja = (int)(ka[z] & 127u), jb = (int)(kb[z] & 127u);
                const float a0 = bperm(ja & 63, ga[z]), a1 = bperm(ja & 63, gb[z]), b0 = bperm(jb & 63, ga[z]), b1 = bperm(jb & 63, gb[z]);
                ga[z] = (ja & 64) ? a1 : a0; gb[z] = (jb & 64) ? b1 : b0;
            }
        }
        v4u uA[4], vA[4], uB[4], vB[4];
#define G_FILL4(s, X, st) do { _Pragma("unroll") for (int i_ = 0; i_ < 4; ++i_) { \
            const int e_ = __builtin_amdgcn_readlane((int)ka[s], 4 * (st) + i_) >> 7; \
            u##X[i_] = __builtin_amdgcn_raw_buffer_load_b128(srdU, (int)l16, e_ * D, 0); v##X[i_] = __builtin_amdgcn_raw_buffer_load_b128(srdV, (int)l16, e_ * D, 0); } } while (0)
#define G_CVH(W, HI) __builtin_bit_cast(h2v, __builtin_amdgcn_cvt_scalef32_pk_f16_fp8((W), 1.0f, (HI)))
#define G_STEP4(s, X, st) do { float pt_[4]; f32x4 ac_[4]; \
              \
            _Pragma("unroll") for (int i_ = 0; i_ < 4; ++i_) { \
                ac_[i_] = __builtin_amdgcn_mfma_f32_16x16x32_fp8_fp8((long)(((unsigned long long)u##X[i_][1] << 32) | u##X[i_][0]), xq[s][0], (f32x4){0.f, 0.f, 0.f, 0.f}, 0, 0, 0); \
                ac_[i_] = __builtin_amdgcn_mfma_f32_16x16x32_fp8_fp8((long)(((unsigned long long)u##X[i_][3] << 32) | u##X[i_][2]), xq[s][1], ac_[i_], 0, 0, 0); } \
            const float gv_ = bperm(4 * (st) + ridx, ga[s]);               \
            _Pragma("unroll") for (int i_ = 0; i_ < 4; ++i_) { \
                const float dv_ = (lane & 2) ? ((lane & 1) ? ac_[i_][3] : ac_[i_][2]) : ((lane & 1) ? ac_[i_][1] : ac_[i_][0]);     \
                pt_[i_] = dg ? dv_ : 0.f; } \
            const float tw_ = reduce4(pt_[0], pt_[1], pt_[2], pt_[3]);     \
            const _Float16 ah_ = (_Float16)(gelu_tanh(tw_ * (1.f / PU_SCALE)) * gv_ * Y_AK);     \
            const h2v ap_ = {ah_, ah_}; const int av_ = __builtin_bit_cast(int, ap_); \
            _Pragma("unroll") for (int i_ = 0; i_ < 4; ++i_) { \
                const h2v a2_ = __builtin_bit_cast(h2v, __builtin_amdgcn_readlane(av_, i_ == 0 ? pos0 : i_ == 1 ? pos1 : i_ == 2 ? pos2 : pos3)); \
                _Pragma("unroll") for (int w_ = 0; w_ < 4; ++w_) { \
                    yh[s][2 * w_] = __builtin_elementwise_fma(G_CVH(v##X[i_][w_], false), a2_, yh[s][2 * w_]); \
                    yh[s][2 * w_ + 1] = __builtin_elementwise_fma(G_CVH(v##X[i_][w_], true), a2_, yh[s][2 * w_ + 1]); } } } while (0)
#define G_SYNC(it) do { if ((it) && !((it) & 3)) __syncthreads(); } while (0)
#pragma unroll 1
        for (int half = 0; half < 2; ++half) {
            __syncthreads();
            if (nv == 4) {
                G_FILL4(0, A, 0);
#pragma unroll 1
                for (int it = 0; it < 16; ++it) {
                    G_SYNC(it);
                    G_FILL4(1, B, it); G_STEP4(0, A, it);
                    G_FILL4(2, A, it); G_STEP4(1, B, it);
                    G_FILL4(3, B, it); G_STEP4(2, A, it);
                    if (it < 15) G_FILL4(0, A, it + 1);
                    G_STEP4(3, B, it);
                }
            } else if (nv == 1) {
                G_FILL4(0, A, 0);
#pragma unroll 1
                for (int it = 0; it < 16; it += 2) {
                    G_SYNC(it);
                    G_FILL4(0, B, it + 1); G_STEP4(0, A, it);
                    if (it < 14) G_FILL4(0, A, it + 2);
                    G_STEP4(0, B, it + 1);
                }
            } else {
#define G_SLOW(s) if ((s) < nv) { _Pragma("unroll 1") for (int it = 0; it < 16; ++it) { G_FILL4(s, A, it); G_STEP4(s, A, it); } }
                G_SLOW(0) G_SLOW(1) G_SLOW(2) G_SLOW(3)
#undef G_SLOW
                __syncthreads(); __syncthreads(); __syncthreads();
            }
#pragma unroll
            for (int s = 0; s < GNS; ++s) { ka[s] = kb[s]; ga[s] = gb[s]; }
        }
#undef G_FILL4
#undef G_STEP4
#undef G_CVH
#undef G_SYNC
        f32x4 g2q[4], b2q[4];
#pragma unroll
        for (int c = 0; c < 4; ++c) { g2q[c] = *(const f32x4*)(g2 + lane * 16 + 4 * c); b2q[c] = *(const f32x4*)(b2 + lane * 16 + 4 * c); }
#pragma unroll
        for (int s = 0; s < GNS; ++s) {
            float sm = 0.f; f32x2 y[8];
            { const int tsafe = tk[s] >= 0 ? tk[s] : t0;
              const v4u x0 = *(const v4u*)(hb + (size_t)tsafe * D + lane * 16), x1 = *(const v4u*)(hb + (size_t)tsafe * D + lane * 16 + 8);
              const f32x2 xr[8] = {(f32x2){bflo(x0.x), bfhi(x0.x)}, (f32x2){bflo(x0.y), bfhi(x0.y)}, (f32x2){bflo(x0.z), bfhi(x0.z)}, (f32x2){bflo(x0.w), bfhi(x0.w)},
                                   (f32x2){bflo(x1.x), bfhi(x1.x)}, (f32x2){bflo(x1.y), bfhi(x1.y)}, (f32x2){bflo(x1.z), bfhi(x1.z)}, (f32x2){bflo(x1.w), bfhi(x1.w)}};
#pragma unroll
              for (int p = 0; p < 8; ++p) { y[p] = xr[p] * ALPHA + (f32x2){(float)yh[s][p].x, (float)yh[s][p].y} * (1.f / (PV_SCALE * Y_AK)); sm += y[p].x + y[p].y; } }
            const float mean = wave_sum(sm) * (1.f / D);
            float s2 = 0.f;
#pragma unroll
            for (int p = 0; p < 8; ++p) { y[p] = y[p] - mean; s2 += y[p].x * y[p].x + y[p].y * y[p].y; }
            const float rstd = __builtin_amdgcn_rsqf(wave_sum(s2) * (1.f / D) + LN_EPS);
            if (dry) asm volatile("" :: "v"(rstd));
            if (tk[s] >= 0 && !dry) {
                const size_t ro = (size_t)tk[s] * D + lane * 16;
                unsigned wb[8];
#pragma unroll
                for (int c = 0; c < 4; ++c) {
                    const f32x4 ga = g2q[c], ba = b2q[c];
                    f32x4 o;
                    o[0] = y[2 * c].x * rstd * ga[0] + ba[0]; o[1] = y[2 * c].y * rstd * ga[1] + ba[1];
                    o[2] = y[2 * c + 1].x * rstd * ga[2] + ba[2]; o[3] = y[2 * c + 1].y * rstd * ga[3] + ba[3];
                    wb[2 * c] = pk2(o[0], o[1]); wb[2 * c + 1] = pk2(o[2], o[3]);
                }
                *(v4u*)(hb + ro) = (v4u){wb[0], wb[1], wb[2], wb[3]}; *(v4u*)(hb + ro + 8) = (v4u){wb[4], wb[5], wb[6], wb[7]};
            }
        }
    }
}

__device__ __forceinline__ void phase_attn(Frame& F, int jl  ) {
    unsigned char* ws = F.ws;
    const bf16* qb = (const bf16*)(ws + WS_QB); const bf16* kvb = (const bf16*)(ws + WS_KVB); bf16* att = (bf16*)(ws + WS_ATT);
    const float* sinks = inp(IN_SINK) + jl * 16;
    constexpr int KS = 144, VSB = 192;
    LAS unsigned char* Kl = F.lds; LAS unsigned char* Vl = F.lds + 256 * KS;
    const int lane = F.lane, ql = lane & 31, hh2 = lane >> 5;
    for (int unit = F.bx; unit < 256; unit += F.G) {
        const int b = unit >> 7, n = (unit >> 1) & 63, kvh = unit & 1;
        const int tokb = b * 8192 + 128 * n;
#pragma unroll
        for (int i = 0; i < 4; ++i) {
            const int id = F.tid + 512 * i, row = id >> 3, ch = id & 7;
            const int tok = (row < 128) ? ((n > 0) ? tokb - 128 + row : tokb + row) : tokb + row - 128;
            const v4u kk = *(const v4u*)(kvb + (size_t)tok * 256 + kvh * 64 + ch * 8);
            const v4u vv = *(const v4u*)(kvb + (size_t)tok * 256 + 128 + kvh * 64 + ch * 8);
            *(LAS v4u*)(Kl + row * KS + ch * 16) = kk; *(LAS v4u*)(Vl + row * VSB + ch * 16) = vv;
        }
        __syncthreads();
        const int hd = kvh * 8 + F.wave;
        const float slope = fexp2(-0.5f * (float)(hd + 1)), sink = sinks[hd];
        const unsigned vlane = (unsigned)(uintptr_t)Vl + (unsigned)((4 * (lane >> 5) + ((lane & 15) >> 2)) * VSB + (16 * ((lane >> 4) & 1) + 4 * (lane & 3)) * 2);
        const GAS bf16* qg = (const GAS bf16*)qb; GAS bf16* ag = (GAS bf16*)att;
        bf16x8 qf[4];
#pragma unroll
        for (int s = 0; s < 4; ++s) qf[s] = *(const GAS bf16x8*)(qg + (size_t)(tokb + ql) * D + hd * 64 + 16 * s + 8 * hh2);
#pragma unroll 1
        for (int qs = 0; qs < 4; ++qs) {
            const int tq = tokb + 32 * qs + ql;
            bf16x8 qn[4];
            { const int tqn = tokb + 32 * (qs < 3 ? qs + 1 : qs) + ql;
#pragma unroll
              for (int s = 0; s < 4; ++s) qn[s] = *(const GAS bf16x8*)(qg + (size_t)tqn * D + hd * 64 + 16 * s + 8 * hh2); }
            f32x16 st[5];
#pragma unroll
            for (int t5 = 0; t5 < 5; ++t5) {
                f32x16 acc;
#pragma unroll
                for (int r = 0; r < 16; ++r) acc[r] = 0.f;
                const int kt = qs + t5;
#pragma unroll
                for (int s = 0; s < 4; ++s) {
                    const bf16x8 kf = *(const LAS bf16x8*)(Kl + (32 * kt + ql) * KS + (16 * s + 8 * hh2) * 2);
                    acc = __builtin_amdgcn_mfma_f32_32x32x16_bf16(kf, qf[s], acc, 0, 0, 0);
                }
                st[t5] = acc;
            }
            const int iq = 32 * qs + ql;
            float m = sink;
#pragma unroll
            for (int t5 = 0; t5 < 5; ++t5)
#pragma unroll
                for (int r = 0; r < 16; ++r) {
                    const int j = 32 * (qs + t5) + (r & 3) + 8 * (r >> 2) + 4 * hh2;
                    const int dist = iq + 128 - j;
                    const bool valid = (dist >= 0) && (dist < 128) && ((n > 0) || (j >= 128));
                    const float sv = valid ? st[t5][r] * 0.125f - slope * (float)dist : -INFINITY;
                    st[t5][r] = sv; m = fmaxf(m, sv);
                }
            m = fmaxf(m, bperm(lane ^ 32, m));
            float l = 0.f;
            v4u pw[5][2];
#pragma unroll
            for (int t5 = 0; t5 < 5; ++t5)
#pragma unroll
                for (int s2 = 0; s2 < 2; ++s2) {
                    float p[8];
#pragma unroll
                    for (int e = 0; e < 8; ++e) { p[e] = fexp2((st[t5][8 * s2 + e] - m) * 1.4426950408889634f); l += p[e]; }
                    pw[t5][s2] = (v4u){pk2(p[0], p[1]), pk2(p[2], p[3]), pk2(p[4], p[5]), pk2(p[6], p[7])};
                }
            l += bperm(lane ^ 32, l);
            l += fexp2((sink - m) * 1.4426950408889634f);
#if defined(DBG_NOATT)
            const float inv = 0.f / l;
#else
            const float inv = 1.0f / l;
#endif
            f32x16 o0, o1;
#pragma unroll
            for (int r = 0; r < 16; ++r) { o0[r] = 0.f; o1[r] = 0.f; }
#pragma unroll
            for (int t5 = 0; t5 < 5; ++t5) {
                const int kt = qs + t5;
#pragma unroll
                for (int s2 = 0; s2 < 2; ++s2) {
                    const bf16x8 pf = __builtin_bit_cast(bf16x8, pw[t5][s2]);
                    s16x4 a0, a1, c0, c1;
                    const unsigned va = vlane + (unsigned)((32 * kt + 16 * s2) * VSB);
                    asm volatile("ds_read_b64_tr_b16 %0, %4\n\tds_read_b64_tr_b16 %1, %4 offset:1536\n\tds_read_b64_tr_b16 %2, %4 offset:64\n\tds_read_b64_tr_b16 %3, %4 offset:1600\n\ts_waitcnt lgkmcnt(0)"
                                 : "=&v"(a0), "=&v"(a1), "=&v"(c0), "=&v"(c1) : "v"(va) : "memory");
                    const bf16x8 vf0 = (bf16x8){a0[0], a0[1], a0[2], a0[3], a1[0], a1[1], a1[2], a1[3]};
                    const bf16x8 vf1 = (bf16x8){c0[0], c0[1], c0[2], c0[3], c1[0], c1[1], c1[2], c1[3]};
                    o0 = __builtin_amdgcn_mfma_f32_32x32x16_bf16(vf0, pf, o0, 0, 0, 0);
                    o1 = __builtin_amdgcn_mfma_f32_32x32x16_bf16(vf1, pf, o1, 0, 0, 0);
                }
            }
            GAS bf16* op = ag + (size_t)tq * D + hd * 64 + 4 * hh2;
#pragma unroll
            for (int g4 = 0; g4 < 4; ++g4) {
                v2u w; w.x = pk2(o0[4 * g4 + 0] * inv, o0[4 * g4 + 1] * inv); w.y = pk2(o0[4 * g4 + 2] * inv, o0[4 * g4 + 3] * inv);
                *(GAS v2u*)(op + 8 * g4) = w;
                v2u x; x.x = pk2(o1[4 * g4 + 0] * inv, o1[4 * g4 + 1] * inv); x.y = pk2(o1[4 * g4 + 2] * inv, o1[4 * g4 + 3] * inv);
                *(GAS v2u*)(op + 32 + 8 * g4) = x;
            }
#pragma unroll
            for (int s = 0; s < 4; ++s) qf[s] = qn[s];
        }
        __syncthreads();
    }
    {
        const float* ck = inp(IN_CK); const float* cv = inp(IN_CV);
        constexpr int KSS = 68;
        LAS float* Ksm = (LAS float*)F.lds; LAS float* Vsm = (LAS float*)(F.lds + 136 * KSS * 4);
        for (int su = F.bx; su < 256; su += F.G) {
            const int db = su >> 1, kvh = su & 1;
            int tid_ = F.tid; asm volatile("" : "+v"(tid_));
            const int hd = kvh * 8 + F.wave;
            const float slope = fexp2(-0.5f * (float)(hd + 1)), sink = sinks[hd];
            LAS unsigned char* Ql = F.lds + 73728 + F.wave * 1024;
            const v4u qrow = *(const v4u*)(qb + (size_t)(TP + db * 8 + (lane >> 3)) * D + hd * 64 + (lane & 7) * 8);
            {
                f32x4 kq[4], vq[4]; v2u kw = {0u, 0u}, vw = {0u, 0u};
#pragma unroll
                for (int i = 0; i < 4; ++i) { const int id = tid_ + 512 * i, j = id >> 4, c4 = (id & 15) * 4;
                    kq[i] = *(const f32x4*)(ck + ((size_t)(db * 128 + j) * 2 + kvh) * 64 + c4); vq[i] = *(const f32x4*)(cv + ((size_t)(db * 128 + j) * 2 + kvh) * 64 + c4); }
                if (tid_ < 128) { const int j = 128 + (tid_ >> 4), c4 = (tid_ & 15) * 4;
                    kw = *(const v2u*)(kvb + (size_t)(TP + db * 8 + j - 128) * 256 + kvh * 64 + c4); vw = *(const v2u*)(kvb + (size_t)(TP + db * 8 + j - 128) * 256 + 128 + kvh * 64 + c4); }
#pragma unroll
                for (int i = 0; i < 4; ++i) { const int id = tid_ + 512 * i, j = id >> 4, c4 = (id & 15) * 4;
                    *(LAS f32x4*)(Ksm + j * KSS + c4) = kq[i]; *(LAS f32x4*)(Vsm + j * 64 + c4) = vq[i]; }
                if (tid_ < 128) { const int j = 128 + (tid_ >> 4), c4 = (tid_ & 15) * 4;
                    *(LAS f32x4*)(Ksm + j * KSS + c4) = (f32x4){bflo(kw.x), bfhi(kw.x), bflo(kw.y), bfhi(kw.y)}; *(LAS f32x4*)(Vsm + j * 64 + c4) = (f32x4){bflo(vw.x), bfhi(vw.x), bflo(vw.y), bfhi(vw.y)}; }
                *(LAS v4u*)(Ql + lane * 16) = qrow;
            }
            __syncthreads();
#pragma unroll 2
            for (int l = 0; l < 8; ++l) {
                const int tq = TP + db * 8 + l;
                v4u qv[8];
#pragma unroll
                for (int i = 0; i < 8; ++i) qv[i] = *(const LAS v4u*)(Ql + l * 128 + i * 16);
                float sc[3];
#pragma unroll
                for (int ps = 0; ps < 3; ++ps) {
                    const int jj = lane + 64 * ps, jr = jj < 136 ? jj : 135;
                    const LAS float* kr = Ksm + jr * KSS;
                    float dot = 0.f;
#pragma unroll
                    for (int i = 0; i < 8; ++i) {
                        const f32x4 k0 = *(const LAS f32x4*)(kr + i * 8), k1 = *(const LAS f32x4*)(kr + i * 8 + 4);
                        dot += bflo(qv[i].x) * k0[0] + bfhi(qv[i].x) * k0[1] + bflo(qv[i].y) * k0[2] + bfhi(qv[i].y) * k0[3]
                             + bflo(qv[i].z) * k1[0] + bfhi(qv[i].z) * k1[1] + bflo(qv[i].w) * k1[2] + bfhi(qv[i].w) * k1[3];
                    }
                    const int dist = l + 128 - jj;
                    const bool valid = (jj < 136) && (dist >= 0) && (dist < 128);
                    sc[ps] = valid ? dot * 0.125f - slope * (float)dist : -INFINITY;
                }
                const float m = fmaxf(wave_max(fmaxf(fmaxf(sc[0], sc[1]), sc[2])), sink);
                const float p0 = fexp2((sc[0] - m) * 1.4426950408889634f), p1 = fexp2((sc[1] - m) * 1.4426950408889634f), p2 = fexp2((sc[2] - m) * 1.4426950408889634f);
                const float lsum = wave_sum(p0 + p1 + p2) + fexp2((sink - m) * 1.4426950408889634f);
                float oa[4] = {0.f, 0.f, 0.f, 0.f};
                const int p0i = __builtin_bit_cast(int, p0), p1i = __builtin_bit_cast(int, p1), p2i = __builtin_bit_cast(int, p2);
#pragma unroll 4
                for (int jb = 0; jb < 64; jb += 4) {
#pragma unroll
                    for (int u = 0; u < 4; ++u) {
                        oa[u] += __builtin_bit_cast(float, __builtin_amdgcn_readlane(p0i, jb + u)) * Vsm[(jb + u) * 64 + lane];
                        oa[u] += __builtin_bit_cast(float, __builtin_amdgcn_readlane(p1i, jb + u)) * Vsm[(jb + u + 64) * 64 + lane];
                    }
                }
#pragma unroll
                for (int jj = 0; jj < 8; ++jj) oa[jj & 3] += __builtin_bit_cast(float, __builtin_amdgcn_readlane(p2i, jj)) * Vsm[(128 + jj) * 64 + lane];
                const float o = (oa[0] + oa[1]) + (oa[2] + oa[3]);
#if defined(DBG_NOATT)
                att[(size_t)tq * D + hd * 64 + lane] = (bf16)f2bf(0.f * o / lsum);
#else
                att[(size_t)tq * D + hd * 64 + lane] = (bf16)f2bf(o / lsum);
#endif
            }
            __syncthreads();
        }
    }
}

#ifndef PH_MASK
#define PH_MASK 0xFFFF
#endif
#define PHM(b) ((PH_MASK >> (b)) & 1)
#ifndef DBG_REP
#define DBG_REP 0
#endif

struct Args { const float* in[29]; float* out; unsigned char* ws; int ph_lo, ph_hi; };
__global__ void __launch_bounds__(NWAVES * 64, 2) yoco_fwd(Args args) {
    extern __shared__ __attribute__((aligned(16))) unsigned char lds_raw[];
    Frame F;
    F.lds = (LAS unsigned char*)lds_raw;
    F.MISC = (volatile LAS unsigned*)(F.lds + MISC_OFF);
    const int wave0 = __builtin_amdgcn_readfirstlane(threadIdx.x >> 6);
    F.tid = threadIdx.x; F.lane = F.tid & 63; F.wave = wave0;
    F.G = gridDim.x;
    F.out = args.out; F.ws = args.ws; F.ctl = (gu32*)(args.ws + WS_CTL);
    GAS unsigned char* wsg = (GAS unsigned char*)args.ws;
    unsigned char* ws = args.ws;
    for (int u = F.tid; u < (LDS_BYTES - LDSCTL_OFF) / 4; u += NWAVES * 64) ((LAS unsigned*)(F.lds + LDSCTL_OFF))[u] = 0u;
    __syncthreads();
    XcdBarrier bar; bar.bar = (unsigned*)(F.ctl + CW_BAR); bar.x = 0; bar.st = nullptr;
    if (MK_N_LAUNCHES == 1) bar = xcd_barrier_post((unsigned*)(F.ctl + CW_BAR), F.MISC + 8);

    for (int it = 2 * args.ph_lo; it < 2 * args.ph_hi; ++it) {
        const int ph = it >> 1;
        int cls = (ph < 2) ? ph + 8 : ((ph - 2) & 7);
        if (cls == 1 && ph >= 18) cls = 10;
        const bool twice = ((DBG_REP >> cls) & 1) != 0;
        if (!(it & 1) && !twice) continue;
        const bool dry = !(it & 1);
#define FRESH() do { int l_; asm volatile("v_mbcnt_lo_u32_b32 %0, -1, 0\n\tv_mbcnt_hi_u32_b32 %0, -1, %0" : "=v"(l_)); F.lane = l_; F.wave = wave0; F.tid = wave0 * 64 + l_; } while (0)
        unsigned char* wsf = args.ws; asm volatile("" : "+s"(wsf));
        asm volatile("" : "+s"(wsg)); ws = (unsigned char*)wsg; F.ws = ws;
        int bx = blockIdx.x, gx = gridDim.x; asm volatile("" : "+s"(bx), "+s"(gx)); F.G = gx; F.bx = bx;
        if (ph == 0) {
            FRESH(); if (PHM(0)) phase_prologue(F);
        } else if (ph == 1) {
            FRESH();
            if (PHM(2)) {
                pg8::Gemm g2{(const bf16*)(ws + WS_PBF), (const bf16*)(ws + WS_PLE), 4 * T, 1024, 256};
                pg8::StaticOrder S2; S2.init(4 * T, 1024, F.G, (bx + 192) % F.G, T / 256);
                EpiBf E2{(bf16*)(ws + WS_PP), 1024};
                pg8::gemm_phase<EpiBf, pg8::StaticOrder, true, true>(F.lds, g2, S2, E2, F.tid);
            }
        } else {
            const int qq = ph - 2, layer = qq >> 3, sub = qq & 7;
            bf16* HBc = (bf16*)(ws + ((layer & 1) ? WS_HB2 : WS_HB));
            bf16* HBn = (bf16*)(ws + ((layer & 1) ? WS_HB : WS_HB2));
            if (sub == 0) {
                FRESH();
                if (!PHM(1)) {} else if (layer < 2) {
                    pg8::Gemm g{HBc, (const bf16*)(ws + WS_WIN) + (size_t)layer * 4096 * 1024, T, 4096, 1024};
                    pg8::StaticOrder S; S.init(T, 4096, F.G, bx);
                    EpiZ E{(bf16*)(ws + WS_Z), inp(IN_BIN) + layer * 4096, (float*)(ws + WS_STATS)};
                    pg8::gemm_phase<EpiZ, pg8::StaticOrder, true, true>(F.lds, g, S, E, F.tid);
                    FRESH(); table_filler(F, layer, 0, (T / 256) * 16);
                } else if (PHM(3)) {
                    const bool first = (layer == 2);
                    pg8::Gemm g{HBc, (const bf16*)(ws + (first ? WS_WQKV : WS_WQ1)), first ? T : TP, first ? 1280 : 1024, 1024};
                    pg8::StaticOrder S; S.init(first ? T : TP, first ? 1280 : 1024, F.G, bx);
                    EpiQKV E{(bf16*)(ws + WS_QB), (bf16*)(ws + WS_KVB), F.out};
                    pg8::gemm_phase<EpiQKV, pg8::StaticOrder, true, true>(F.lds, g, S, E, F.tid);
                    FRESH();
                    if (!first) sgemm64(F, g.A, g.Bt, TP, TS / 64, 16, g.K, E);
                    if (first) table_filler(F, layer, 0, (T / 256) * 5);
                }
            } else if (sub == 1) {
                FRESH();
                if (layer < 2) { if (PHM(4)) phase_spatial(F, layer); } else { F.ws = wsf; if (PHM(5)) phase_attn(F, layer - 2); }
            } else if (sub == 2 && PHM(6)) {
                FRESH();
                const bool isa = layer < 2;
                pg8::Gemm g{isa ? (const bf16*)(ws + WS_GATED) : (const bf16*)(ws + WS_ATT),
                            isa ? (const bf16*)(ws + WS_WOUT) + (size_t)layer * 1024 * 2048 : (const bf16*)(ws + WS_WO) + (size_t)(layer - 2) * 1024 * 1024, TP, 1024, isa ? 2048 : 1024};
                pg8::StaticOrder S; S.init(TP, 1024, F.G, bx);
                EpiPre E{(bf16*)(ws + WS_PRE), HBc, isa ? inp(IN_BOUT) + layer * 1024 : nullptr};
                pg8::gemm_phase<EpiPre, pg8::StaticOrder, true, true>(F.lds, g, S, E, F.tid);
                FRESH(); sgemm64(F, g.A, g.Bt, TP, TS / 64, 16, g.K, E);
            } else if (sub == 3 && PHM(7)) {
                FRESH();
                phase_ln1(F, layer, HBc);
            } else if (sub == 4 && PHM(8)) {
                FRESH();
                pg8::Gemm g{(const bf16*)(ws + WS_WQK) + (size_t)layer * 2048 * 1024, HBc, 2048, T, 1024};
                pg8::StaticOrder S; S.init(2048, T, F.G, bx);
                EpiF32 E{(unsigned*)(ws + WS_SC), T};
                pg8::gemm_phase<EpiF32, pg8::StaticOrder, true, true>(F.lds, g, S, E, F.tid);
                FRESH(); table_filler(F, layer, 1, 8 * (T / 256));
                if (layer == 3) table_filler(F, layer, 0, 8 * (T / 256));
            } else if (sub == 5 && PHM(9)) {
                FRESH();
                phase_topk(F);
            } else if (sub == 6 && PHM(10)) {
                FRESH();
                phase_gather(F, layer, HBc, ((DBG_REP >> 6) & 1) ? dry : false);
            } else if (sub == 7 && PHM(11)) {
                FRESH();
                pg8::Gemm g{HBc, (const bf16*)(ws + WS_GATE) + (size_t)layer * 1024 * 1024, TP, 1024, 1024};
                pg8::StaticOrder S; S.init(TP, 1024, F.G, bx);
                EpiGate E{HBc, HBn, (const bf16*)(ws + WS_PP) + (size_t)layer * T * 1024, inp(IN_GB) + layer * 1024, layer == 3 ? F.out : nullptr};
                pg8::gemm_phase<EpiGate, pg8::StaticOrder, true, true>(F.lds, g, S, E, F.tid);
                FRESH(); sgemm64(F, g.A, g.Bt, TP, TS / 64, 16, g.K, E);
            }
        }
        const bool same_wg_seam = (MK_N_LAUNCHES == 1) && (ph >= 2) && (((ph - 2) & 7) == 5);
        if (ph == 1 && MK_N_LAUNCHES == 1) { }
        else if (same_wg_seam) { asm volatile("s_waitcnt vmcnt(0)" ::: "memory"); __syncthreads(); }
        else if (it + 1 < 2 * args.ph_hi) { int l_; asm volatile("v_mbcnt_lo_u32_b32 %0, -1, 0\n\tv_mbcnt_hi_u32_b32 %0, -1, %0" : "=v"(l_)); xcd_barrier(bar, wave0 * 64 + l_); if ((DBG_REP >> 11) & 1) xcd_barrier(bar, wave0 * 64 + l_); }
    }
}

extern "C" void kernel_launch(void* const* d_in, const int* in_sizes, int n_in, void* d_out, int out_size, void* d_ws, size_t ws_size, hipStream_t stream) {
    static int grid = 0;
    if (grid == 0) {
        if (n_in != 29 || (size_t)out_size != O_END || ws_size < WS_END) {
            fprintf(stderr, "kernel_launch: built for 29 inputs, %zu outputs, >= %zu bytes of workspace; got n_in %d, out %d, ws %zu; nothing launched\n", (size_t)O_END, (size_t)WS_END, n_in, out_size, ws_size);
            grid = -1; return;
        }
        int dev = 0, cus = 0;
        if (hipGetDevice(&dev) != hipSuccess || hipDeviceGetAttribute(&cus, hipDeviceAttributeMultiprocessorCount, dev) != hipSuccess) { grid = -1; return; }
        if (hipFuncSetAttribute((const void*)yoco_fwd, hipFuncAttributeMaxDynamicSharedMemorySize, LDS_BYTES) != hipSuccess) { fprintf(stderr, "kernel_launch: hipFuncSetAttribute failed\n"); grid = -1; return; }
        (void)hipGetLastError();
        grid = cus;
    }
    if (grid < 0) return;
    if (hipMemsetAsync((char*)d_ws + WS_CTL, 0, CTL_ZERO_BYTES, stream) != hipSuccess) { fprintf(stderr, "kernel_launch: hipMemsetAsync failed\n"); return; }
    Args a{};
    for (int i = 0; i < 29; ++i) a.in[i] = (const float*)d_in[i];
    a.out = (float*)d_out; a.ws = (unsigned char*)d_ws;
#if MK_N_LAUNCHES == 1
    a.ph_lo = 0; a.ph_hi = NPHASE;
    hipLaunchKernelGGL(yoco_fwd, dim3(grid), dim3(NWAVES * 64), LDS_BYTES, stream, a);
#else
    for (int ph = 0; ph < NPHASE; ++ph) { a.ph_lo = ph; a.ph_hi = ph + 1; hipLaunchKernelGGL(yoco_fwd, dim3(grid), dim3(NWAVES * 64), LDS_BYTES, stream, a); }
#endif
    const hipError_t le = hipPeekAtLastError();
    if (le != hipSuccess) fprintf(stderr, "kernel_launch: launch failed: %s (grid %d)\n", hipGetErrorName(le), grid);
}
```

Before: 3.570 ms.

## Rework PEER top-k sorting network and restructure expert gather into U/V passes

Replaces the bitonic sort16 with an optimal 60-comparator network that runs float max/min on the raw score bits, and loads scores through buffer resources. It prunes the product-key candidate set to the 16 pairs that can reach the top-16 and reverses the index encoding. The expert gather is split into separate U and V streaming passes with more tokens per pass and LDS-staged keys and weights, and the p0 transpose loads are changed to scalar loads. Together these aim to cut ALU work in top-k and improve memory-level parallelism in the gather. In exchange they add more LDS use and barrier complexity, and the gather now always receives the dry flag.

```diff
diff --git a/kernel.hip b/kernel.hip
--- a/kernel.hip
+++ b/kernel.hip
@@ -175,7 +175,7 @@
 constexpr size_t WS_GATE = 53 * MiB;
 constexpr size_t WS_WSB = 61 * MiB;
 constexpr size_t WS_PU = 64 * MiB;
-constexpr size_t WS_PV = 192 * MiB;
+constexpr size_t WS_PV = 128 * MiB;
 constexpr size_t WS_PBF = 320 * MiB;
 constexpr size_t WS_PP = 354 * MiB;
 constexpr size_t WS_HF = 490 * MiB;
@@ -618,11 +618,11 @@
 
 __device__ __forceinline__ void p0_transpose_item(const float* W, int K, int N, bf16* WT, int row_off, LAS float* scr, int item, int lane) {
     const int nblk = N / 32, kb = item / nblk, nb = item % nblk, k0 = 64 * kb, n0 = 32 * nb;
-    f32x4 tv[8];
-#pragma unroll
-    for (int i = 0; i < 8; ++i) { const int kk = 8 * i + (lane >> 3); tv[i] = *(const f32x4*)(W + (size_t)(k0 + kk) * N + n0 + (lane & 7) * 4); }
-#pragma unroll
-    for (int i = 0; i < 8; ++i) { const int kk = 8 * i + (lane >> 3); LAS float* d = scr + kk * 33 + (lane & 7) * 4; d[0] = tv[i][0]; d[1] = tv[i][1]; d[2] = tv[i][2]; d[3] = tv[i][3]; }
+    float tv[32];
+#pragma unroll
+    for (int i = 0; i < 32; ++i) { const int kk = 2 * i + (lane >> 5); tv[i] = W[(size_t)(k0 + kk) * N + n0 + (lane & 31)]; }
+#pragma unroll
+    for (int i = 0; i < 32; ++i) { const int kk = 2 * i + (lane >> 5); scr[kk * 33 + (lane & 31)] = tv[i]; }
     LDS_WAIT(); asm volatile("" ::: "memory");
     const int c = lane & 7;
 #pragma unroll
@@ -904,68 +904,69 @@
     }
 }
 
-__device__ __forceinline__ unsigned f2key(float s) { const unsigned u = __builtin_bit_cast(unsigned, s); return (u & 0x80000000u) ? ~u : (u | 0x80000000u); }
-__device__ __forceinline__ float key2f(unsigned k, unsigned mask) { const unsigned u = (k & 0x80000000u) ? (k & 0x7fffffffu) : ~k; return __builtin_bit_cast(float, u & ~mask); }
-__device__ __forceinline__ void ce_desc(unsigned& x, unsigned& y) { const unsigned hi = x > y ? x : y, lo = x > y ? y : x; x = hi; y = lo; }
-__device__ __forceinline__ void sort16(unsigned (&a)[16]) {
-#pragma unroll
-    for (int k = 2; k <= 16; k <<= 1)
-#pragma unroll
-        for (int j = k >> 1; j > 0; j >>= 1)
-#pragma unroll
-            for (int i = 0; i < 16; ++i) { const int l = i ^ j; if (l > i) { if ((i & k) == 0) ce_desc(a[i], a[l]); else ce_desc(a[l], a[i]); } }
-}
-__device__ __forceinline__ void merge16(unsigned (&top)[16], const unsigned (&g)[16]) {
-#pragma unroll
-    for (int i = 0; i < 16; ++i) top[i] = top[i] > g[15 - i] ? top[i] : g[15 - i];
+__device__ __forceinline__ unsigned kmaxf(unsigned x, unsigned y) { unsigned r; asm("v_max_f32 %0, %1, %2" : "=v"(r) : "v"(x), "v"(y)); return r; }
+__device__ __forceinline__ unsigned kminf(unsigned x, unsigned y) { unsigned r; asm("v_min_f32 %0, %1, %2" : "=v"(r) : "v"(x), "v"(y)); return r; }
+template <bool FK> __device__ __forceinline__ unsigned kmax(unsigned x, unsigned y) { if (FK) return kmaxf(x, y); return x > y ? x : y; }
+template <bool FK> __device__ __forceinline__ void ce_desc(unsigned& x, unsigned& y) { unsigned hi, lo; if (FK) { hi = kmaxf(x, y); lo = kminf(x, y); } else { hi = x > y ? x : y; lo = x > y ? y : x; } x = hi; y = lo; }
+template <bool FK> __device__ __forceinline__ void sort16(unsigned (&a)[16]) {
+#define CE(i, j) ce_desc<FK>(a[i], a[j]);
+    CE(0, 13) CE(1, 12) CE(2, 15) CE(3, 14) CE(4, 8) CE(5, 6) CE(7, 11) CE(9, 10)
+    CE(0, 5) CE(1, 7) CE(2, 9) CE(3, 4) CE(6, 13) CE(8, 14) CE(10, 15) CE(11, 12)
+    CE(0, 1) CE(2, 3) CE(4, 5) CE(6, 8) CE(7, 9) CE(10, 11) CE(12, 13) CE(14, 15)
+    CE(0, 2) CE(1, 3) CE(4, 10) CE(5, 11) CE(6, 7) CE(8, 9) CE(12, 14) CE(13, 15)
+    CE(1, 2) CE(3, 12) CE(4, 6) CE(5, 7) CE(8, 10) CE(9, 11) CE(13, 14)
+    CE(1, 4) CE(2, 6) CE(5, 8) CE(7, 10) CE(9, 13) CE(11, 14)
+    CE(2, 4) CE(3, 6) CE(9, 12) CE(11, 13)
+    CE(3, 5) CE(6, 8) CE(7, 9) CE(10, 12)
+    CE(3, 4) CE(5, 6) CE(7, 8) CE(9, 10) CE(11, 12)
+    CE(6, 7) CE(8, 9)
+#undef CE
+}
+template <bool FK> __device__ __forceinline__ void bitonic16(unsigned (&a)[16]) {
 #pragma unroll
     for (int j = 8; j > 0; j >>= 1)
 #pragma unroll
-        for (int i = 0; i < 16; ++i) { const int l = i ^ j; if (l > i) ce_desc(top[i], top[l]); }
-}
-__device__ __forceinline__ void top16_of_128(const unsigned* sp, int p, unsigned (&top)[16]) {
-    unsigned nx[16];
-#pragma unroll
-    for (int i = 0; i < 16; ++i) nx[i] = sp[(size_t)i * T];
+        for (int i = 0; i < 16; ++i) { const int l = i ^ j; if (l > i) ce_desc<FK>(a[i], a[l]); }
+}
+template <bool FK> __device__ __forceinline__ void merge16(unsigned (&top)[16], const unsigned (&g)[16]) {
+#pragma unroll
+    for (int i = 0; i < 16; ++i) top[i] = kmax<FK>(top[i], g[15 - i]);
+    bitonic16<FK>(top);
+}
+__device__ __forceinline__ unsigned ld_sc(__amdgpu_buffer_rsrc_t SC, int n, unsigned bo) { return (unsigned)__builtin_amdgcn_raw_buffer_load_b32(SC, (int)bo, n * (T * 4), 0); }
+template <int NB, bool DUAL> __device__ __forceinline__ void top16_of_128(__amdgpu_buffer_rsrc_t SC, unsigned bo, int p, unsigned (&t1)[16], unsigned (&t2)[16]) {
+    unsigned nx[NB][16];
+#pragma unroll
+    for (int b = 0; b < NB; ++b)
+#pragma unroll
+        for (int i = 0; i < 16; ++i) nx[b][i] = ld_sc(SC, b * 16 + i, bo);
 #pragma unroll 1
-    for (int grp = 0; grp < 8; ++grp) {
-        unsigned g[16];
-#pragma unroll
-        for (int i = 0; i < 16; ++i) g[i] = (f2key(p ? bfhi(nx[i]) : bflo(nx[i])) & ~127u) | (unsigned)(127 - (grp * 16 + i));
-        if (grp < 7) {
-#pragma unroll
-            for (int i = 0; i < 16; ++i) nx[i] = sp[(size_t)((grp + 1) * 16 + i) * T];
-        }
-        sort16(g);
-        if (grp == 0) {
-#pragma unroll
-            for (int i = 0; i < 16; ++i) top[i] = g[i];
-        } else merge16(top, g);
-    }
-}
-__device__ __forceinline__ void top16x2_of_128(const unsigned* sp, unsigned (&t1)[16], unsigned (&t2)[16]) {
-    unsigned nx[16];
-#pragma unroll
-    for (int i = 0; i < 16; ++i) nx[i] = sp[(size_t)i * T];
-#pragma unroll 1
-    for (int grp = 0; grp < 8; ++grp) {
-        unsigned g1[16], g2[16];
-#pragma unroll
-        for (int i = 0; i < 16; ++i) { const unsigned ix = (unsigned)(127 - (grp * 16 + i)); g1[i] = (f2key(bflo(nx[i])) & ~127u) | ix; g2[i] = (f2key(bfhi(nx[i])) & ~127u) | ix; }
-        if (grp < 7) {
-#pragma unroll
-            for (int i = 0; i < 16; ++i) nx[i] = sp[(size_t)((grp + 1) * 16 + i) * T];
-        }
-        sort16(g1); sort16(g2);
-        if (grp == 0) {
-#pragma unroll
-            for (int i = 0; i < 16; ++i) { t1[i] = g1[i]; t2[i] = g2[i]; }
-        } else { merge16(t1, g1); merge16(t2, g2); }
+    for (int it = 0; it < 8 / NB; ++it) {
+#pragma unroll
+        for (int b = 0; b < NB; ++b) {
+            const int grp = it * NB + b;
+            unsigned g1[16], g2[16];
+#pragma unroll
+            for (int i = 0; i < 16; ++i) {
+                const unsigned ix = (unsigned)(127 - (grp * 16 + i));
+                if (DUAL) { g1[i] = (nx[b][i] << 16) | ix; g2[i] = (nx[b][i] & 0xffff0000u) | ix; }
+                else g1[i] = (p ? (nx[b][i] & 0xffff0000u) : (nx[b][i] << 16)) | ix;
+            }
+            if (it + 1 < 8 / NB) {
+#pragma unroll
+                for (int i = 0; i < 16; ++i) nx[b][i] = ld_sc(SC, (grp + NB) * 16 + i, bo);
+            }
+            sort16<true>(g1); if (DUAL) sort16<true>(g2);
+            if (b == 0 && it == 0) {
+#pragma unroll
+                for (int i = 0; i < 16; ++i) { t1[i] = g1[i]; if (DUAL) t2[i] = g2[i]; }
+            } else { merge16<true>(t1, g1); if (DUAL) merge16<true>(t2, g2); }
+        }
     }
 }
 __device__ __forceinline__ void phase_topk(Frame& F) {
     unsigned char* ws = F.ws;
-    const unsigned* SC = (const unsigned*)(ws + WS_SC);
+    const __amdgpu_buffer_rsrc_t SC = __builtin_amdgcn_make_buffer_rsrc((void*)(ws + WS_SC), (short)0, 1024 * T * 4, 0x00020000);
     int* eidx = (int*)(ws + WS_EIDX); float* gwt = (float*)(ws + WS_GW);
     LAS unsigned char* ib = F.lds + F.tid * 32;
     const int tpb = (T + F.G - 1) / F.G, t0 = F.bx * tpb, cnt = (T - t0) < tpb ? (T - t0 > 0 ? T - t0 : 0) : tpb;
@@ -981,8 +982,9 @@
         const int itc = act ? it : 0;
         const int h = itc / cnt, t = t0 + itc % cnt;
         unsigned l1[16], l2[16];
+        const unsigned bo = (unsigned)((h * 128) * T + t) * 4u;
         if (rnd == 1 && pairs) {
-            top16_of_128(SC + (size_t)(h * 128) * T + t, pp, l1);
+            top16_of_128<1, false>(SC, bo, pp, l1, l2);
 #pragma unroll
             for (int i = 0; i < 16; ++i) l2[i] = (unsigned)__builtin_amdgcn_update_dpp(0, (int)l1[i], 0xB1, 0xF, 0xF, true);
             if (pp) {
@@ -990,35 +992,38 @@
                 for (int i = 0; i < 16; ++i) { const unsigned x = l1[i]; l1[i] = l2[i]; l2[i] = x; }
             }
         } else {
-            top16x2_of_128(SC + (size_t)(h * 128) * T + t, l1, l2);
+            top16_of_128<1, true>(SC, bo, 0, l1, l2);
         }
         float v1[16], v2[16];
 #pragma unroll
-        for (int i = 0; i < 16; ++i) { v1[i] = key2f(l1[i], 127u); v2[i] = key2f(l2[i], 127u); ib[i] = (unsigned char)(127u - (l1[i] & 127u)); ib[16 + i] = (unsigned char)(127u - (l2[i] & 127u)); }
-        unsigned c[4][16];
-        {
-            int k = 0;
-#pragma unroll
-            for (int a = 0; a < 16; ++a)
-#pragma unroll
-                for (int b = 0; b < 16; ++b)
-                    if ((a + 1) * (b + 1) <= 16) { c[k >> 4][k & 15] = (f2key(v1[a] + v2[b]) & ~255u) | (unsigned)(255 - (16 * a + b)); ++k; }
-#pragma unroll
-            for (; k < 64; ++k) c[k >> 4][k & 15] = 0u;
-        }
-        sort16(c[0]); sort16(c[1]); sort16(c[2]); sort16(c[3]);
-        merge16(c[0], c[1]); merge16(c[0], c[2]); merge16(c[0], c[3]);
-        float e[16], sum = 0.f; const float mx = key2f(c[0][0], 255u);
-#pragma unroll
-        for (int i = 0; i < 16; ++i) { e[i] = fexp2((key2f(c[0][i], 255u) - mx) * 1.4426950408889634f); sum += e[i]; }
+        for (int i = 0; i < 16; ++i) { v1[i] = __builtin_bit_cast(float, l1[i] & ~127u); v2[i] = __builtin_bit_cast(float, l2[i] & ~127u); ib[i] = (unsigned char)l1[i]; ib[16 + i] = (unsigned char)l2[i];     }
+#define CK(a, b) ((__builtin_bit_cast(unsigned, v1[a] + v2[b]) & ~255u) | (unsigned)(255 - (16 * (a) + (b))))
+        unsigned c[3][16];
+#pragma unroll
+        for (int i = 0; i < 16; ++i) c[0][i] = CK(0, i);
+#pragma unroll
+        for (int i = 0; i < 8; ++i) { c[1][i] = CK(1, i); c[1][8 + i] = CK(15 - i, 0); }
+        bitonic16<true>(c[1]);
+        c[2][0] = CK(2, 0); c[2][1] = CK(2, 1); c[2][2] = CK(2, 2); c[2][3] = CK(2, 3); c[2][4] = CK(2, 4);
+        c[2][5] = CK(3, 0); c[2][6] = CK(3, 1); c[2][7] = CK(3, 2); c[2][8] = CK(3, 3);
+        c[2][9] = CK(4, 0); c[2][10] = CK(4, 1); c[2][11] = CK(4, 2);
+        c[2][12] = CK(5, 0); c[2][13] = CK(5, 1); c[2][14] = CK(6, 0); c[2][15] = CK(6, 1);
+        sort16<true>(c[2]);
+        merge16<true>(c[0], c[1]); merge16<true>(c[0], c[2]);
+        c[0][15] = kmax<true>(c[0][15], CK(7, 0)); c[0][14] = kmax<true>(c[0][14], CK(7, 1));
+#undef CK
+        bitonic16<true>(c[0]);
+        float e[16], sum = 0.f; const float mx = __builtin_bit_cast(float, c[0][0] & ~255u);
+#pragma unroll
+        for (int i = 0; i < 16; ++i) { e[i] = fexp2((__builtin_bit_cast(float, c[0][i] & ~255u) - mx) * 1.4426950408889634f); sum += e[i]; }
         const float inv = 1.0f / sum;
         int* eo = eidx + (size_t)t * 128 + h * 16; float* go = gwt + (size_t)t * 128 + h * 16;
         LDS_WAIT();
 #pragma unroll
         for (int i = 0; i < 16; ++i) {
             const unsigned ab = 255u - (c[0][i] & 255u);
-            const int i1 = ib[ab >> 4], i2 = ib[16 + (ab & 15u)];
-            if (wr) { eo[i] = i1 * 128 + i2; go[i] = e[i] * inv; }
+            const int r1 = ib[ab >> 4], r2 = ib[16 + (ab & 15u)];
+            if (wr) { eo[i] = 16383 - (r1 * 128 + r2); go[i] = e[i] * inv; }
         }
         LDS_WAIT();
     }
@@ -1081,7 +1086,7 @@
             }
         }
 }
-constexpr int GNS = 4;
+constexpr int GNS = 9, GNV = 4;
 __device__ __forceinline__ void phase_gather(Frame& F, int layer, bf16* hb, bool dry = false) {
     unsigned char* ws = F.ws;
     const int* eidx = (const int*)(ws + WS_EIDX); const float* gwt = (const float*)(ws + WS_GW);
@@ -1094,132 +1099,256 @@
     const bool dg = (lane >> 4) == ((lane & 15) >> 2);
     const int ridx = (int)(reduce4(1.f / 64.f, 2.f / 64.f, 3.f / 64.f, 4.f / 64.f) + 0.5f) - 1;
     const int pos0 = __builtin_ctzll(__ballot(ridx == 0)), pos1 = __builtin_ctzll(__ballot(ridx == 1)), pos2 = __builtin_ctzll(__ballot(ridx == 2)), pos3 = __builtin_ctzll(__ballot(ridx == 3));
-    const int npass = ((cnt + NWAVES - 1) / NWAVES + GNS - 1) / GNS;
+    LAS unsigned* aL = (LAS unsigned*)(F.lds + F.wave * 16384);
+    const int kmax = (cnt + NWAVES - 1) / NWAVES;
+    const int npass = (kmax + GNS - 1) / GNS;
 #pragma unroll 1
     for (int pass = 0; pass < npass; ++pass) {
-        long xq[GNS][2]; h2v yh[GNS][8];
-        unsigned ka[GNS], kb[GNS]; float ga[GNS], gb[GNS]; int tk[GNS];
-        int nv = 0;
-#pragma unroll
-        for (int s = 0; s < GNS; ++s) {
-            const int tt = F.wave + NWAVES * (GNS * pass + s);
-            const bool ok = tt < cnt; const int t = ok ? t0 + tt : t0;
-            tk[s] = ok ? t : -1; nv += ok ? 1 : 0;
-            {
+        const int tb = F.wave + NWAVES * GNS * pass;
+        int nv = (cnt - tb + NWAVES - 1) / NWAVES; nv = nv < 0 ? 0 : (nv > GNS ? GNS : nv);
+        nv = __builtin_amdgcn_readfirstlane(nv);
+        LAS unsigned* kL = (LAS unsigned*)(F.lds + F.wave * 16384 + 8192);
+        v4u uA[4], uB[4];
+#define G_SYNC(it) do { if ((it) && !((it) & 3)) __syncthreads(); } while (0)
+#define G_FILL(SR, s, X, st) do { unsigned lo_ = l16; asm volatile("" : "+v"(lo_));     \
+            _Pragma("unroll") for (int i_ = 0; i_ < 4; ++i_) { \
+            const int e_ = (int)((unsigned)__builtin_amdgcn_readlane((int)ka[s], 4 * (st) + i_) >> 16); \
+            u##X[i_] = __builtin_amdgcn_raw_buffer_load_b128(SR, (int)lo_, e_ * D, 0); } } while (0)
+        {
+            long xq[GNS][2];
+            unsigned ka[GNS + 1], kb[GNS + 1];
+#pragma unroll
+            for (int s = 0; s < GNS; ++s) {
+                const int t = (s < nv) ? t0 + tb + NWAVES * s : t0;
                 const v4u x0 = *(const v4u*)(hb + (size_t)t * D + lane * 16), x1 = *(const v4u*)(hb + (size_t)t * D + lane * 16 + 8);
                 int q0 = __builtin_amdgcn_cvt_pk_fp8_f32(bflo(x0.x), bfhi(x0.x), 0, false); q0 = __builtin_amdgcn_cvt_pk_fp8_f32(bflo(x0.y), bfhi(x0.y), q0, true);
                 int q1 = __builtin_amdgcn_cvt_pk_fp8_f32(bflo(x0.z), bfhi(x0.z), 0, false); q1 = __builtin_amdgcn_cvt_pk_fp8_f32(bflo(x0.w), bfhi(x0.w), q1, true);
                 int q2 = __builtin_amdgcn_cvt_pk_fp8_f32(bflo(x1.x), bfhi(x1.x), 0, false); q2 = __builtin_amdgcn_cvt_pk_fp8_f32(bflo(x1.y), bfhi(x1.y), q2, true);
                 int q3 = __builtin_amdgcn_cvt_pk_fp8_f32(bflo(x1.z), bfhi(x1.z), 0, false); q3 = __builtin_amdgcn_cvt_pk_fp8_f32(bflo(x1.w), bfhi(x1.w), q3, true);
                 xq[s][0] = (long)(((unsigned long long)(unsigned)q1 << 32) | (unsigned)q0); xq[s][1] = (long)(((unsigned long long)(unsigned)q3 << 32) | (unsigned)q2);
-#pragma unroll
-                for (int p = 0; p < 8; ++p) yh[s][p] = (h2v){(_Float16)0.f, (_Float16)0.f};
-            }
-            ka[s] = ((unsigned)eidx[(size_t)t * 128 + lane] << 7) | (unsigned)lane;
-            kb[s] = ((unsigned)eidx[(size_t)t * 128 + 64 + lane] << 7) | (unsigned)(64 + lane);
-            ga[s] = gwt[(size_t)t * 128 + lane]; gb[s] = gwt[(size_t)t * 128 + 64 + lane];
-        }
-        nv = __builtin_amdgcn_readfirstlane(nv);
-        if (nv > 2) gsort4(ka, kb, lane); else if (nv > 0) gsort2(ka[0], kb[0], ka[1], kb[1], lane);
-#pragma unroll
-        for (int z = 0; z < GNS; ++z) {
-            if (z < nv) {
-                const int ja = (int)(ka[z] & 127u), jb = (int)(kb[z] & 127u);
-                const float a0 = bperm(ja & 63, ga[z]), a1 = bperm(ja & 63, gb[z]), b0 = bperm(jb & 63, ga[z]), b1 = bperm(jb & 63, gb[z]);
-                ga[z] = (ja & 64) ? a1 : a0; gb[z] = (jb & 64) ? b1 : b0;
-            }
-        }
-        v4u uA[4], vA[4], uB[4], vB[4];
-#define G_FILL4(s, X, st) do { _Pragma("unroll") for (int i_ = 0; i_ < 4; ++i_) { \
-            const int e_ = __builtin_amdgcn_readlane((int)ka[s], 4 * (st) + i_) >> 7; \
-            u##X[i_] = __builtin_amdgcn_raw_buffer_load_b128(srdU, (int)l16, e_ * D, 0); v##X[i_] = __builtin_amdgcn_raw_buffer_load_b128(srdV, (int)l16, e_ * D, 0); } } while (0)
-#define G_CVH(W, HI) __builtin_bit_cast(h2v, __builtin_amdgcn_cvt_scalef32_pk_f16_fp8((W), 1.0f, (HI)))
-#define G_STEP4(s, X, st) do { float pt_[4]; f32x4 ac_[4]; \
-              \
+                const _Float16 w0 = (_Float16)gwt[(size_t)t * 128 + lane], w1 = (_Float16)gwt[(size_t)t * 128 + 64 + lane];
+                ka[s] = ((unsigned)eidx[(size_t)t * 128 + lane] << 16) | (unsigned)__builtin_bit_cast(unsigned short, w0);
+                kb[s] = ((unsigned)eidx[(size_t)t * 128 + 64 + lane] << 16) | (unsigned)__builtin_bit_cast(unsigned short, w1);
+            }
+            ka[GNS] = 0u; kb[GNS] = 0u;
+            if (nv > 0) { unsigned a4[4] = {ka[0], ka[1], ka[2], ka[3]}, b4[4] = {kb[0], kb[1], kb[2], kb[3]}; gsort4(a4, b4, lane);
+#pragma unroll
+                for (int z = 0; z < 4; ++z) { ka[z] = a4[z]; kb[z] = b4[z]; } }
+            if (nv > 4) { unsigned a4[4] = {ka[4], ka[5], ka[6], ka[7]}, b4[4] = {kb[4], kb[5], kb[6], kb[7]}; gsort4(a4, b4, lane);
+#pragma unroll
+                for (int z = 0; z < 4; ++z) { ka[4 + z] = a4[z]; kb[4 + z] = b4[z]; } }
+            if (nv > 8) gsort2(ka[8], kb[8], ka[9], kb[9], lane);
+#pragma unroll
+            for (int z = 0; z < GNS; ++z) { kL[z * 128 + lane] = ka[z]; kL[z * 128 + 64 + lane] = kb[z]; }
+#define G_STEPU(s, X, st) do { float pt_[4]; f32x4 ac_[4]; \
             _Pragma("unroll") for (int i_ = 0; i_ < 4; ++i_) { \
                 ac_[i_] = __builtin_amdgcn_mfma_f32_16x16x32_fp8_fp8((long)(((unsigned long long)u##X[i_][1] << 32) | u##X[i_][0]), xq[s][0], (f32x4){0.f, 0.f, 0.f, 0.f}, 0, 0, 0); \
                 ac_[i_] = __builtin_amdgcn_mfma_f32_16x16x32_fp8_fp8((long)(((unsigned long long)u##X[i_][3] << 32) | u##X[i_][2]), xq[s][1], ac_[i_], 0, 0, 0); } \
-            const float gv_ = bperm(4 * (st) + ridx, ga[s]);               \
+            const unsigned short gh_ = (unsigned short)__builtin_amdgcn_ds_bpermute((4 * (st) + ridx) << 2, (int)ka[s]); const float gv_ = (float)__builtin_bit_cast(_Float16, gh_);     \
             _Pragma("unroll") for (int i_ = 0; i_ < 4; ++i_) { \
-                const float dv_ = (lane & 2) ? ((lane & 1) ? ac_[i_][3] : ac_[i_][2]) : ((lane & 1) ? ac_[i_][1] : ac_[i_][0]);     \
+                const float dv_ = (lane & 2) ? ((lane & 1) ? ac_[i_][3] : ac_[i_][2]) : ((lane & 1) ? ac_[i_][1] : ac_[i_][0]); \
                 pt_[i_] = dg ? dv_ : 0.f; } \
             const float tw_ = reduce4(pt_[0], pt_[1], pt_[2], pt_[3]);     \
-            const _Float16 ah_ = (_Float16)(gelu_tanh(tw_ * (1.f / PU_SCALE)) * gv_ * Y_AK);     \
+            const _Float16 ah_ = (_Float16)(gelu_tanh(tw_ * (1.f / PU_SCALE)) * gv_ * Y_AK); \
+            const h2v ap_ = {ah_, ah_}; \
+            if ((lane & 15) == 0) aL[(s) * 128 + half * 64 + 4 * (st) + ridx] = __builtin_bit_cast(unsigned, ap_); } while (0)
+            h2v y8[8]; v4u vA[4], vB[4];
+#pragma unroll
+            for (int p = 0; p < 8; ++p) y8[p] = (h2v){(_Float16)0.f, (_Float16)0.f};
+#define G_CVH8(W, HI) __builtin_bit_cast(h2v, __builtin_amdgcn_cvt_scalef32_pk_f16_fp8((W), 1.0f, (HI)))
+#define G_FILL8(X, st) do { unsigned lo_ = l16; asm volatile("" : "+v"(lo_)); \
+            _Pragma("unroll") for (int i_ = 0; i_ < 4; ++i_) { \
+            const int e_ = (int)((unsigned)__builtin_amdgcn_readlane((int)ka[8], 4 * (st) + i_) >> 16); \
+            u##X[i_] = __builtin_amdgcn_raw_buffer_load_b128(srdU, (int)lo_, e_ * D, 0); v##X[i_] = __builtin_amdgcn_raw_buffer_load_b128(srdV, (int)lo_, e_ * D, 0); } } while (0)
+#define G_STEPU8(X, st) do { float pt_[4]; f32x4 ac_[4]; \
+            _Pragma("unroll") for (int i_ = 0; i_ < 4; ++i_) { \
+                ac_[i_] = __builtin_amdgcn_mfma_f32_16x16x32_fp8_fp8((long)(((unsigned long long)u##X[i_][1] << 32) | u##X[i_][0]), xq[8][0], (f32x4){0.f, 0.f, 0.f, 0.f}, 0, 0, 0); \
+                ac_[i_] = __builtin_amdgcn_mfma_f32_16x16x32_fp8_fp8((long)(((unsigned long long)u##X[i_][3] << 32) | u##X[i_][2]), xq[8][1], ac_[i_], 0, 0, 0); } \
+            const unsigned short gh_ = (unsigned short)__builtin_amdgcn_ds_bpermute((4 * (st) + ridx) << 2, (int)ka[8]); const float gv_ = (float)__builtin_bit_cast(_Float16, gh_); \
+            _Pragma("unroll") for (int i_ = 0; i_ < 4; ++i_) { \
+                const float dv_ = (lane & 2) ? ((lane & 1) ? ac_[i_][3] : ac_[i_][2]) : ((lane & 1) ? ac_[i_][1] : ac_[i_][0]); \
+                pt_[i_] = dg ? dv_ : 0.f; } \
+            const float tw_ = reduce4(pt_[0], pt_[1], pt_[2], pt_[3]); \
+            const _Float16 ah_ = (_Float16)(gelu_tanh(tw_ * (1.f / PU_SCALE)) * gv_ * Y_AK); \
             const h2v ap_ = {ah_, ah_}; const int av_ = __builtin_bit_cast(int, ap_); \
             _Pragma("unroll") for (int i_ = 0; i_ < 4; ++i_) { \
                 const h2v a2_ = __builtin_bit_cast(h2v, __builtin_amdgcn_readlane(av_, i_ == 0 ? pos0 : i_ == 1 ? pos1 : i_ == 2 ? pos2 : pos3)); \
                 _Pragma("unroll") for (int w_ = 0; w_ < 4; ++w_) { \
-                    yh[s][2 * w_] = __builtin_elementwise_fma(G_CVH(v##X[i_][w_], false), a2_, yh[s][2 * w_]); \
-                    yh[s][2 * w_ + 1] = __builtin_elementwise_fma(G_CVH(v##X[i_][w_], true), a2_, yh[s][2 * w_ + 1]); } } } while (0)
-#define G_SYNC(it) do { if ((it) && !((it) & 3)) __syncthreads(); } while (0)
+                    y8[2 * w_] = __builtin_elementwise_fma(G_CVH8(v##X[i_][w_], false), a2_, y8[2 * w_]); \
+                    y8[2 * w_ + 1] = __builtin_elementwise_fma(G_CVH8(v##X[i_][w_], true), a2_, y8[2 * w_ + 1]); } } } while (0)
 #pragma unroll 1
-        for (int half = 0; half < 2; ++half) {
-            __syncthreads();
-            if (nv == 4) {
-                G_FILL4(0, A, 0);
+            for (int half = 0; half < 2; ++half) {
+                __syncthreads();
+                if (nv != 8) {
+                    G_FILL(srdU, 0, A, 0);
 #pragma unroll 1
-                for (int it = 0; it < 16; ++it) {
+                    for (int it = 0; it < 16; it += 2) {
+                        G_SYNC(it);
+                        G_FILL(srdU, 1, B, it); G_STEPU(0, A, it); G_FILL(srdU, 2, A, it); G_STEPU(1, B, it); G_FILL(srdU, 3, B, it); G_STEPU(2, A, it);
+                        G_FILL(srdU, 4, A, it); G_STEPU(3, B, it); G_FILL(srdU, 5, B, it); G_STEPU(4, A, it); G_FILL(srdU, 6, A, it); G_STEPU(5, B, it);
+                        G_FILL(srdU, 7, B, it); G_STEPU(6, A, it); G_FILL8(A, it); G_STEPU(7, B, it); G_FILL(srdU, 0, B, it + 1); G_STEPU8(A, it);
+                        G_FILL(srdU, 1, A, it + 1); G_STEPU(0, B, it + 1); G_FILL(srdU, 2, B, it + 1); G_STEPU(1, A, it + 1); G_FILL(srdU, 3, A, it + 1); G_STEPU(2, B, it + 1);
+                        G_FILL(srdU, 4, B, it + 1); G_STEPU(3, A, it + 1); G_FILL(srdU, 5, A, it + 1); G_STEPU(4, B, it + 1); G_FILL(srdU, 6, B, it + 1); G_STEPU(5, A, it + 1);
+                        G_FILL(srdU, 7, A, it + 1); G_STEPU(6, B, it + 1); G_FILL8(B, it + 1); G_STEPU(7, A, it + 1);
+                        if (it < 14) G_FILL(srdU, 0, A, it + 2);
+                        G_STEPU8(B, it + 1);
+                    }
+                } else {
+                    G_FILL(srdU, 0, A, 0);
+#pragma unroll 1
+                    for (int it = 0; it < 16; ++it) {
+                        G_SYNC(it);
+                        G_FILL(srdU, 1, B, it); G_STEPU(0, A, it); G_FILL(srdU, 2, A, it); G_STEPU(1, B, it); G_FILL(srdU, 3, B, it); G_STEPU(2, A, it);
+                        G_FILL(srdU, 4, A, it); G_STEPU(3, B, it); G_FILL(srdU, 5, B, it); G_STEPU(4, A, it); G_FILL(srdU, 6, A, it); G_STEPU(5, B, it);
+                        G_FILL(srdU, 7, B, it); G_STEPU(6, A, it);
+                        if (it < 15) G_FILL(srdU, 0, A, it + 1);
+                        G_STEPU(7, B, it);
+                    }
+                }
+#pragma unroll
+                for (int s = 0; s < GNS; ++s) ka[s] = kb[s];
+            }
+#undef G_STEPU
+#undef G_STEPU8
+#undef G_FILL8
+#undef G_CVH8
+            if (nv == GNS) {
+                const int t = t0 + tb + NWAVES * (GNS - 1);
+                float sm = 0.f; f32x2 y[8];
+                { const v4u x0 = *(const v4u*)(hb + (size_t)t * D + lane * 16), x1 = *(const v4u*)(hb + (size_t)t * D + lane * 16 + 8);
+                  const f32x2 xr[8] = {(f32x2){bflo(x0.x), bfhi(x0.x)}, (f32x2){bflo(x0.y), bfhi(x0.y)}, (f32x2){bflo(x0.z), bfhi(x0.z)}, (f32x2){bflo(x0.w), bfhi(x0.w)},
+                                       (f32x2){bflo(x1.x), bfhi(x1.x)}, (f32x2){bflo(x1.y), bfhi(x1.y)}, (f32x2){bflo(x1.z), bfhi(x1.z)}, (f32x2){bflo(x1.w), bfhi(x1.w)}};
+#pragma unroll
+                  for (int p = 0; p < 8; ++p) { y[p] = xr[p] * ALPHA + (f32x2){(float)y8[p].x, (float)y8[p].y} * (1.f / (PV_SCALE * Y_AK)); sm += y[p].x + y[p].y; } }
+                const float mean = wave_sum(sm) * (1.f / D);
+                float s2 = 0.f;
+#pragma unroll
+                for (int p = 0; p < 8; ++p) { y[p] = y[p] - mean; s2 += y[p].x * y[p].x + y[p].y * y[p].y; }
+                const float rstd = __builtin_amdgcn_rsqf(wave_sum(s2) * (1.f / D) + LN_EPS);
+                if (dry) asm volatile("" :: "v"(rstd));
+                if (!dry) {
+                    const size_t ro = (size_t)t * D + lane * 16;
+                    unsigned wb[8];
+#pragma unroll
+                    for (int c = 0; c < 4; ++c) {
+                        const f32x4 ga = *(const f32x4*)(g2 + lane * 16 + 4 * c), ba = *(const f32x4*)(b2 + lane * 16 + 4 * c);
+                        f32x4 o;
+                        o[0] = y[2 * c].x * rstd * ga[0] + ba[0]; o[1] = y[2 * c].y * rstd * ga[1] + ba[1];
+                        o[2] = y[2 * c + 1].x * rstd * ga[2] + ba[2]; o[3] = y[2 * c + 1].y * rstd * ga[3] + ba[3];
+                        wb[2 * c] = pk2(o[0], o[1]); wb[2 * c + 1] = pk2(o[2], o[3]);
+                    }
+                    *(v4u*)(hb + ro) = (v4u){wb[0], wb[1], wb[2], wb[3]}; *(v4u*)(hb + ro + 8) = (v4u){wb[4], wb[5], wb[6], wb[7]};
+                }
+            }
+        }
+#define G_CVH(W, HI) __builtin_bit_cast(h2v, __builtin_amdgcn_cvt_scalef32_pk_f16_fp8((W), 1.0f, (HI)))
+#define G_STEPV(s, X, st) do { const v4u a4_ = *(const LAS v4u*)(aL + sg[s] * 128 + half * 64 + 4 * (st));     \
+            _Pragma("unroll") for (int i_ = 0; i_ < 4; ++i_) { \
+                const h2v a2_ = __builtin_bit_cast(h2v, __builtin_amdgcn_readfirstlane((int)a4_[i_])); \
+                _Pragma("unroll") for (int w_ = 0; w_ < 4; ++w_) { \
+                    yh[s][2 * w_] = __builtin_elementwise_fma(G_CVH(u##X[i_][w_], false), a2_, yh[s][2 * w_]); \
+                    yh[s][2 * w_ + 1] = __builtin_elementwise_fma(G_CVH(u##X[i_][w_], true), a2_, yh[s][2 * w_ + 1]); } } } while (0)
+#pragma unroll 1
+        for (int vp = 0; vp < (GNS - 1 + GNV - 1) / GNV; ++vp) {
+            const int sb = GNV * vp;
+            int nvv = (nv < GNS - 1 ? nv : GNS - 1) - sb; nvv = nvv < 0 ? 0 : (nvv > GNV ? GNV : nvv);
+            int sg[GNV];
+#pragma unroll
+            for (int s = 0; s < GNV; ++s) sg[s] = (sb + s < GNS - 1) ? sb + s : GNS - 2;
+            unsigned ka[GNV]; h2v yh[GNV][8];
+#pragma unroll
+            for (int s = 0; s < GNV; ++s)
+#pragma unroll
+                for (int p = 0; p < 8; ++p) yh[s][p] = (h2v){(_Float16)0.f, (_Float16)0.f};
+            if (nvv >= 2) {
+                unsigned kb[GNV];
+#pragma unroll
+                for (int s = 0; s < GNV; ++s) { ka[s] = kL[sg[s] * 128 + lane]; kb[s] = kL[sg[s] * 128 + 64 + lane]; }
+                __syncthreads();
+                const int half = 0;
+#define G_FILLH(s, X, st) do { unsigned lo_ = l16; asm volatile("" : "+v"(lo_)); const unsigned kk_ = ((st) & 16) ? kb[s] : ka[s]; \
+            _Pragma("unroll") for (int i_ = 0; i_ < 4; ++i_) { \
+            const int e_ = (int)((unsigned)__builtin_amdgcn_readlane((int)kk_, (4 * (st) + i_) & 63) >> 16); \
+            u##X[i_] = __builtin_amdgcn_raw_buffer_load_b128(srdV, (int)lo_, e_ * D, 0); } } while (0)
+                v4u uC[4], uD[4];
+                G_FILLH(0, A, 0); G_FILLH(1, B, 0); G_FILLH(2, C, 0); G_FILLH(3, D, 0);
+#pragma unroll 1
+                for (int it = 0; it < 32; ++it) {
+                    const int itn = it < 31 ? it + 1 : 31;
                     G_SYNC(it);
-                    G_FILL4(1, B, it); G_STEP4(0, A, it);
-                    G_FILL4(2, A, it); G_STEP4(1, B, it);
-                    G_FILL4(3, B, it); G_STEP4(2, A, it);
-                    if (it < 15) G_FILL4(0, A, it + 1);
-                    G_STEP4(3, B, it);
-                }
-            } else if (nv == 1) {
-                G_FILL4(0, A, 0);
+                    G_STEPV(0, A, it); G_FILLH(0, A, itn);
+                    G_STEPV(1, B, it); G_FILLH(1, B, itn);
+                    G_STEPV(2, C, it); G_FILLH(2, C, itn);
+                    G_STEPV(3, D, it); G_FILLH(3, D, itn);
+                }
+#undef G_FILLH
+            } else
 #pragma unroll 1
-                for (int it = 0; it < 16; it += 2) {
-                    G_SYNC(it);
-                    G_FILL4(0, B, it + 1); G_STEP4(0, A, it);
-                    if (it < 14) G_FILL4(0, A, it + 2);
-                    G_STEP4(0, B, it + 1);
-                }
-            } else {
-#define G_SLOW(s) if ((s) < nv) { _Pragma("unroll 1") for (int it = 0; it < 16; ++it) { G_FILL4(s, A, it); G_STEP4(s, A, it); } }
-                G_SLOW(0) G_SLOW(1) G_SLOW(2) G_SLOW(3)
-#undef G_SLOW
-                __syncthreads(); __syncthreads(); __syncthreads();
-            }
-#pragma unroll
-            for (int s = 0; s < GNS; ++s) { ka[s] = kb[s]; ga[s] = gb[s]; }
-        }
-#undef G_FILL4
-#undef G_STEP4
+            for (int half = 0; half < 2; ++half) {
+#pragma unroll
+                for (int s = 0; s < GNV; ++s) ka[s] = kL[sg[s] * 128 + half * 64 + lane];
+                __syncthreads();
+                if (nvv == 0) { __syncthreads(); __syncthreads(); __syncthreads(); }
+                else if (nvv == 1) {
+                    G_FILL(srdV, 0, A, 0);
+#pragma unroll 1
+                    for (int it = 0; it < 16; it += 2) {
+                        G_SYNC(it);
+                        G_FILL(srdV, 0, B, it + 1); G_STEPV(0, A, it);
+                        if (it < 14) G_FILL(srdV, 0, A, it + 2);
+                        G_STEPV(0, B, it + 1);
+                    }
+                } else {
+                    v4u uC[4], uD[4];
+                    G_FILL(srdV, 0, A, 0); G_FILL(srdV, 1, B, 0); G_FILL(srdV, 2, C, 0); G_FILL(srdV, 3, D, 0);
+#pragma unroll 1
+                    for (int it = 0; it < 16; ++it) {
+                        const int itn = it < 15 ? it + 1 : 15;
+                        G_SYNC(it);
+                        G_STEPV(0, A, it); G_FILL(srdV, 0, A, itn);
+                        G_STEPV(1, B, it); G_FILL(srdV, 1, B, itn);
+                        G_STEPV(2, C, it); G_FILL(srdV, 2, C, itn);
+                        G_STEPV(3, D, it); G_FILL(srdV, 3, D, itn);
+                    }
+                }
+            }
+            f32x4 g2q[4], b2q[4];
+#pragma unroll
+            for (int c = 0; c < 4; ++c) { g2q[c] = *(const f32x4*)(g2 + lane * 16 + 4 * c); b2q[c] = *(const f32x4*)(b2 + lane * 16 + 4 * c); }
+#pragma unroll
+            for (int s = 0; s < GNV; ++s) {
+                const int t = (s < nvv) ? t0 + tb + NWAVES * (sb + s) : t0;
+                float sm = 0.f; f32x2 y[8];
+                { const v4u x0 = *(const v4u*)(hb + (size_t)t * D + lane * 16), x1 = *(const v4u*)(hb + (size_t)t * D + lane * 16 + 8);
+                  const f32x2 xr[8] = {(f32x2){bflo(x0.x), bfhi(x0.x)}, (f32x2){bflo(x0.y), bfhi(x0.y)}, (f32x2){bflo(x0.z), bfhi(x0.z)}, (f32x2){bflo(x0.w), bfhi(x0.w)},
+                                       (f32x2){bflo(x1.x), bfhi(x1.x)}, (f32x2){bflo(x1.y), bfhi(x1.y)}, (f32x2){bflo(x1.z), bfhi(x1.z)}, (f32x2){bflo(x1.w), bfhi(x1.w)}};
+#pragma unroll
+                  for (int p = 0; p < 8; ++p) { y[p] = xr[p] * ALPHA + (f32x2){(float)yh[s][p].x, (float)yh[s][p].y} * (1.f / (PV_SCALE * Y_AK)); sm += y[p].x + y[p].y; } }
+                const float mean = wave_sum(sm) * (1.f / D);
+                float s2 = 0.f;
+#pragma unroll
+                for (int p = 0; p < 8; ++p) { y[p] = y[p] - mean; s2 += y[p].x * y[p].x + y[p].y * y[p].y; }
+                const float rstd = __builtin_amdgcn_rsqf(wave_sum(s2) * (1.f / D) + LN_EPS);
+                if (dry) asm volatile("" :: "v"(rstd));
+                if (s < nvv && !dry) {
+                    const size_t ro = (size_t)t * D + lane * 16;
+                    unsigned wb[8];
+#pragma unroll
+                    for (int c = 0; c < 4; ++c) {
+                        const f32x4 ga = g2q[c], ba = b2q[c];
+                        f32x4 o;
+                        o[0] = y[2 * c].x * rstd * ga[0] + ba[0]; o[1] = y[2 * c].y * rstd * ga[1] + ba[1];
+                        o[2] = y[2 * c + 1].x * rstd * ga[2] + ba[2]; o[3] = y[2 * c + 1].y * rstd * ga[3] + ba[3];
+                        wb[2 * c] = pk2(o[0], o[1]); wb[2 * c + 1] = pk2(o[2], o[3]);
+                    }
+                    *(v4u*)(hb + ro) = (v4u){wb[0], wb[1], wb[2], wb[3]}; *(v4u*)(hb + ro + 8) = (v4u){wb[4], wb[5], wb[6], wb[7]};
+                }
+            }
+        }
+#undef G_STEPV
 #undef G_CVH
+#undef G_FILL
 #undef G_SYNC
-        f32x4 g2q[4], b2q[4];
-#pragma unroll
-        for (int c = 0; c < 4; ++c) { g2q[c] = *(const f32x4*)(g2 + lane * 16 + 4 * c); b2q[c] = *(const f32x4*)(b2 + lane * 16 + 4 * c); }
-#pragma unroll
-        for (int s = 0; s < GNS; ++s) {
-            float sm = 0.f; f32x2 y[8];
-            { const int tsafe = tk[s] >= 0 ? tk[s] : t0;
-              const v4u x0 = *(const v4u*)(hb + (size_t)tsafe * D + lane * 16), x1 = *(const v4u*)(hb + (size_t)tsafe * D + lane * 16 + 8);
-              const f32x2 xr[8] = {(f32x2){bflo(x0.x), bfhi(x0.x)}, (f32x2){bflo(x0.y), bfhi(x0.y)}, (f32x2){bflo(x0.z), bfhi(x0.z)}, (f32x2){bflo(x0.w), bfhi(x0.w)},
-                                   (f32x2){bflo(x1.x), bfhi(x1.x)}, (f32x2){bflo(x1.y), bfhi(x1.y)}, (f32x2){bflo(x1.z), bfhi(x1.z)}, (f32x2){bflo(x1.w), bfhi(x1.w)}};
-#pragma unroll
-              for (int p = 0; p < 8; ++p) { y[p] = xr[p] * ALPHA + (f32x2){(float)yh[s][p].x, (float)yh[s][p].y} * (1.f / (PV_SCALE * Y_AK)); sm += y[p].x + y[p].y; } }
-            const float mean = wave_sum(sm) * (1.f / D);
-            float s2 = 0.f;
-#pragma unroll
-            for (int p = 0; p < 8; ++p) { y[p] = y[p] - mean; s2 += y[p].x * y[p].x + y[p].y * y[p].y; }
-            const float rstd = __builtin_amdgcn_rsqf(wave_sum(s2) * (1.f / D) + LN_EPS);
-            if (dry) asm volatile("" :: "v"(rstd));
-            if (tk[s] >= 0 && !dry) {
-                const size_t ro = (size_t)tk[s] * D + lane * 16;
-                unsigned wb[8];
-#pragma unroll
-                for (int c = 0; c < 4; ++c) {
-                    const f32x4 ga = g2q[c], ba = b2q[c];
-                    f32x4 o;
-                    o[0] = y[2 * c].x * rstd * ga[0] + ba[0]; o[1] = y[2 * c].y * rstd * ga[1] + ba[1];
-                    o[2] = y[2 * c + 1].x * rstd * ga[2] + ba[2]; o[3] = y[2 * c + 1].y * rstd * ga[3] + ba[3];
-                    wb[2 * c] = pk2(o[0], o[1]); wb[2 * c + 1] = pk2(o[2], o[3]);
-                }
-                *(v4u*)(hb + ro) = (v4u){wb[0], wb[1], wb[2], wb[3]}; *(v4u*)(hb + ro + 8) = (v4u){wb[4], wb[5], wb[6], wb[7]};
-            }
-        }
     }
 }
 
@@ -1504,7 +1633,7 @@
                 phase_topk(F);
             } else if (sub == 6 && PHM(10)) {
                 FRESH();
-                phase_gather(F, layer, HBc, ((DBG_REP >> 6) & 1) ? dry : false);
+                phase_gather(F, layer, HBc, dry);
             } else if (sub == 7 && PHM(11)) {
                 FRESH();
                 pg8::Gemm g{HBc, (const bf16*)(ws + WS_GATE) + (size_t)layer * 1024 * 1024, TP, 1024, 1024};
```

Result: faster. 3.250 ms (-9.0%).
